# Kernel optimization log

Measured on AMD Instinct MI355X. Metric: run time of the kernel, lower is better.

Reference implementation:

```python
"""Interleaved hybrid decoder trunk: 4 pre-norm residual layers over one shared residual stream.

Layer i uses token mixer (i mod 3): 0 = sliding-window GQA with attention sinks and a
shared T5 relative-position bias, 1 = short gated convolution (LFM2 style), 2 = causal
multi-scale pooling mixer (PoolFormer style). Every layer is followed by a dense SwiGLU FFN.
16 learned meta tokens are prepended before layer 0 and dropped after the final RMSNorm.

Inputs:  x (BATCH, SEQ, D_MODEL) float32 plus parameters (see setup_inputs).
Output:  (BATCH, SEQ, D_MODEL).
"""
import math
import jax, jax.numpy as jnp
from jax import lax

D_MODEL = 1024
BATCH = 2
SEQ = 8192
DEPTH = 4

N_MIXERS = 3
N_META = 16
RMS_EPS = 1e-6
N_HEADS = 16
N_KV_HEADS = 4
HEAD_DIM = 64
GROUP = N_HEADS // N_KV_HEADS
WINDOW = 128
BLOCK = 128
N_BUCKETS = 32
MAX_DISTANCE = 128
CONV_WIDTH = 3
POOL_WINDOWS = (2, 4, 8, 16)
N_POOL_GROUPS = len(POOL_WINDOWS)
POOL_GROUP_DIM = D_MODEL // N_POOL_GROUPS
D_FF = ((8 * D_MODEL + 3 * 256 - 1) // (3 * 256)) * 256
N_ATTN = len(range(0, DEPTH, N_MIXERS))
N_CONV = len(range(1, DEPTH, N_MIXERS))
N_POOL = len(range(2, DEPTH, N_MIXERS))


def rms_norm(x, g):
    xf = x.astype(jnp.float32)
    y = xf * lax.rsqrt(jnp.mean(xf * xf, axis=-1, keepdims=True) + RMS_EPS)
    return (y * g.astype(jnp.float32)).astype(x.dtype)


def rel_bucket(dist):
    """T5 unidirectional bucket of a causal distance (query_pos - key_pos >= 0)."""
    max_exact = N_BUCKETS // 2
    d = jnp.maximum(dist, 0)
    df = jnp.maximum(d, 1).astype(jnp.float32)
    large = max_exact + (jnp.log(df / max_exact) / math.log(MAX_DISTANCE / max_exact)
                         * (N_BUCKETS - max_exact)).astype(jnp.int32)
    large = jnp.minimum(large, N_BUCKETS - 1)
    return jnp.where(d < max_exact, d, large)


def rel_bias(rel_table, dist):
    """dist (...,) int -> bias (H, ...) float32."""
    b = rel_table.astype(jnp.float32)[rel_bucket(dist)]
    return jnp.moveaxis(b, -1, 0)


def sliding_window_attention(h, w_qkv, b_qkv, w_o, b_o, sinks, rel_table):
    """h (B, N_META + S, D). Real queries see all meta keys plus a causal window of 128 real keys."""
    bsz, L, _ = h.shape
    S = L - N_META
    nb = S // BLOCK
    qkv = h @ w_qkv + b_qkv
    q, k, v = jnp.split(qkv, [N_HEADS * HEAD_DIM, (N_HEADS + N_KV_HEADS) * HEAD_DIM], axis=-1)
    q = q.reshape(bsz, L, N_KV_HEADS, GROUP, HEAD_DIM) * (HEAD_DIM ** -0.5)
    k = k.reshape(bsz, L, N_KV_HEADS, HEAD_DIM)
    v = v.reshape(bsz, L, N_KV_HEADS, HEAD_DIM)
    qm, qr = q[:, :N_META], q[:, N_META:]
    km, kr = k[:, :N_META], k[:, N_META:]
    vm, vr = v[:, :N_META], v[:, N_META:]
    sink = sinks.astype(jnp.float32).reshape(N_KV_HEADS, GROUP)

    im = jnp.arange(N_META)
    dist_mm = im[:, None] - im[None, :]
    s_mm = jnp.einsum('bqkgd,bmkd->bkgqm', qm, km).astype(jnp.float32)
    s_mm = s_mm + rel_bias(rel_table, dist_mm).reshape(N_KV_HEADS, GROUP, N_META, N_META)
    s_mm = jnp.where(dist_mm >= 0, s_mm, -jnp.inf)
    sink_mm = jnp.broadcast_to(sink[None, :, :, None, None], s_mm.shape[:-1] + (1,))
    p_mm = jax.nn.softmax(jnp.concatenate([s_mm, sink_mm], axis=-1), axis=-1)[..., :N_META]
    o_m = jnp.einsum('bkgqm,bmkd->bqkgd', p_mm.astype(v.dtype), vm)
    o_m = o_m.reshape(bsz, N_META, N_HEADS * HEAD_DIM)

    qb = qr.reshape(bsz, nb, BLOCK, N_KV_HEADS, GROUP, HEAD_DIM)
    kb = jnp.pad(kr, ((0, 0), (BLOCK, 0), (0, 0), (0, 0))).reshape(bsz, nb + 1, BLOCK, N_KV_HEADS, HEAD_DIM)
    vb = jnp.pad(vr, ((0, 0), (BLOCK, 0), (0, 0), (0, 0))).reshape(bsz, nb + 1, BLOCK, N_KV_HEADS, HEAD_DIM)
    k_band = jnp.concatenate([kb[:, :-1], kb[:, 1:]], axis=2)
    v_band = jnp.concatenate([vb[:, :-1], vb[:, 1:]], axis=2)

    iq = jnp.arange(BLOCK)[:, None]
    jk = jnp.arange(2 * BLOCK)[None, :]
    dist_band = BLOCK + iq - jk
    blk = jnp.arange(nb)[:, None, None]
    valid = (dist_band >= 0) & (dist_band < WINDOW) & ((blk > 0) | (jk >= BLOCK))
    bias_band = rel_bias(rel_table, dist_band).reshape(N_KV_HEADS, GROUP, BLOCK, 2 * BLOCK)

    qpos = N_META + jnp.arange(nb)[:, None] * BLOCK + jnp.arange(BLOCK)[None, :]
    dist_meta = qpos[:, :, None] - im[None, None, :]
    bias_meta = jnp.moveaxis(rel_bias(rel_table, dist_meta), 0, 1)
    bias_meta = bias_meta.reshape(nb, N_KV_HEADS, GROUP, BLOCK, N_META)

    s_band = jnp.einsum('bnqkgd,bnskd->bnkgqs', qb, k_band).astype(jnp.float32) + bias_band
    s_band = jnp.where(valid[None, :, None, None], s_band, -jnp.inf)
    s_meta = jnp.einsum('bnqkgd,bmkd->bnkgqm', qb, km).astype(jnp.float32) + bias_meta[None]
    sink_b = jnp.broadcast_to(sink[None, None, :, :, None, None], s_band.shape[:-1] + (1,))
    p = jax.nn.softmax(jnp.concatenate([s_meta, s_band, sink_b], axis=-1), axis=-1)
    p_meta = p[..., :N_META].astype(v.dtype)
    p_band = p[..., N_META:N_META + 2 * BLOCK].astype(v.dtype)
    o_r = (jnp.einsum('bnkgqm,bmkd->bnqkgd', p_meta, vm)
           + jnp.einsum('bnkgqs,bnskd->bnqkgd', p_band, v_band))
    o_r = o_r.reshape(bsz, S, N_HEADS * HEAD_DIM)

    o = jnp.concatenate([o_m, o_r], axis=1)
    return o @ w_o + b_o


def short_conv_mixer(h, w_in, conv_w, w_out):
    """y = W_out( B * conv_w3( C * u ) ), [B, C, u] = W_in h; causal depthwise width-3 conv."""
    L = h.shape[1]
    gate_b, gate_c, u = jnp.split(h @ w_in, 3, axis=-1)
    z = gate_c * u
    zp = jnp.pad(z, ((0, 0), (CONV_WIDTH - 1, 0), (0, 0)))
    conv = sum(conv_w[t] * zp[:, t:t + L] for t in range(CONV_WIDTH))
    return (gate_b * conv) @ w_out


def pooling_mixer(h, w_pool, scale):
    """Four channel groups: trailing mean over 2/4/8/16 positions minus the token, per-group linear, per-channel scale."""
    bsz, L, D = h.shape
    hf = h.astype(jnp.float32).reshape(bsz, L, N_POOL_GROUPS, POOL_GROUP_DIM)
    cs = jnp.pad(lax.cumsum(hf, axis=1), ((0, 0), (1, 0), (0, 0), (0, 0)))
    t = jnp.arange(L)[:, None]
    win = jnp.array(POOL_WINDOWS, dtype=jnp.int32)[None, :]
    lo = jnp.maximum(t + 1 - win, 0)
    count = jnp.minimum(win, t + 1).astype(jnp.float32)
    lower = cs[:, lo, jnp.arange(N_POOL_GROUPS)[None, :], :]
    mix = (cs[:, 1:] - lower) / count[None, :, :, None] - hf
    out = jnp.einsum('blgc,gcd->blgd', mix.astype(h.dtype), w_pool).reshape(bsz, L, D)
    return out * scale


def swiglu(h, w_gate, w_up, w_down):
    return (jax.nn.silu(h @ w_gate) * (h @ w_up)) @ w_down


def setup_inputs(seed: int = 0) -> dict:
    key = jax.random.key(seed)
    ks = jax.random.split(key, 20)
    f32 = jnp.float32
    qkv_out = (N_HEADS + 2 * N_KV_HEADS) * HEAD_DIM
    nrm = lambda k, shape, s: jax.random.normal(k, shape, f32) * s
    return {
        "x": nrm(ks[0], (BATCH, SEQ, D_MODEL), 1.0),
        "meta_tokens": nrm(ks[1], (N_META, D_MODEL), 1.0),
        "rel_bias_table": nrm(ks[2], (N_BUCKETS, N_HEADS), 0.5),
        "norm_mix": 1.0 + nrm(ks[3], (DEPTH, D_MODEL), 0.02),
        "norm_ffn": 1.0 + nrm(ks[4], (DEPTH, D_MODEL), 0.02),
        "norm_final": 1.0 + nrm(ks[5], (D_MODEL,), 0.02),
        "attn_w_qkv": nrm(ks[6], (N_ATTN, D_MODEL, qkv_out), D_MODEL ** -0.5),
        "attn_b_qkv": nrm(ks[7], (N_ATTN, qkv_out), 0.02),
        "attn_w_o": nrm(ks[8], (N_ATTN, N_HEADS * HEAD_DIM, D_MODEL), (N_HEADS * HEAD_DIM) ** -0.5),
        "attn_b_o": nrm(ks[9], (N_ATTN, D_MODEL), 0.02),
        "attn_sinks": nrm(ks[10], (N_ATTN, N_HEADS), 1.0),
        "conv_w_in": nrm(ks[11], (N_CONV, D_MODEL, 3 * D_MODEL), D_MODEL ** -0.5),
        "conv_w": nrm(ks[12], (N_CONV, CONV_WIDTH, D_MODEL), CONV_WIDTH ** -0.5),
        "conv_w_out": nrm(ks[13], (N_CONV, D_MODEL, D_MODEL), D_MODEL ** -0.5),
        "pool_w": nrm(ks[14], (N_POOL, N_POOL_GROUPS, POOL_GROUP_DIM, POOL_GROUP_DIM), POOL_GROUP_DIM ** -0.5),
        "pool_scale": 1.0 + nrm(ks[15], (N_POOL, D_MODEL), 0.1),
        "ffn_w_gate": nrm(ks[16], (DEPTH, D_MODEL, D_FF), D_MODEL ** -0.5),
        "ffn_w_up": nrm(ks[17], (DEPTH, D_MODEL, D_FF), D_MODEL ** -0.5),
        "ffn_w_down": nrm(ks[18], (DEPTH, D_FF, D_MODEL), D_FF ** -0.5),
    }


def reference(x, meta_tokens, rel_bias_table, norm_mix, norm_ffn, norm_final,
              attn_w_qkv, attn_b_qkv, attn_w_o, attn_b_o, attn_sinks,
              conv_w_in, conv_w, conv_w_out,
              pool_w, pool_scale,
              ffn_w_gate, ffn_w_up, ffn_w_down):
    bsz = x.shape[0]
    meta = jnp.broadcast_to(meta_tokens.astype(x.dtype)[None], (bsz, N_META, D_MODEL))
    h = jnp.concatenate([meta, x], axis=1)
    for i in range(DEPTH):
        kind, j = i % N_MIXERS, i // N_MIXERS
        a = rms_norm(h, norm_mix[i])
        if kind == 0:
            m = sliding_window_attention(a, attn_w_qkv[j], attn_b_qkv[j], attn_w_o[j], attn_b_o[j],
                                         attn_sinks[j], rel_bias_table)
        elif kind == 1:
            m = short_conv_mixer(a, conv_w_in[j], conv_w[j], conv_w_out[j])
        else:
            m = pooling_mixer(a, pool_w[j], pool_scale[j])
        h = h + m.astype(h.dtype)
        h = h + swiglu(rms_norm(h, norm_ffn[i]), ffn_w_gate[i], ffn_w_up[i], ffn_w_down[i])
    h = rms_norm(h, norm_final)
    return h[:, N_META:]
```

## Files before the change

kernel.hip:

```cpp
#include <hip/hip_runtime.h>
#include <cstdio>
#include <cstdint>

#ifndef MK_N_LAUNCHES
#define MK_N_LAUNCHES 1
#endif

#define LAS __attribute__((address_space(3)))
#define GAS __attribute__((address_space(1)))
typedef unsigned short bf16_t;
typedef short bf16x8 __attribute__((ext_vector_type(8)));
typedef short s16x4 __attribute__((ext_vector_type(4)));
typedef float f32x2 __attribute__((ext_vector_type(2)));
typedef float f32x4 __attribute__((ext_vector_type(4)));
typedef float f32x16 __attribute__((ext_vector_type(16)));
typedef unsigned u32x2 __attribute__((ext_vector_type(2)));
typedef unsigned u32x4 __attribute__((ext_vector_type(4)));
typedef __bf16 bf16x2_t __attribute__((ext_vector_type(2)));

constexpr int D = 1024, NB = 2, S = 8192, NMETA = 16, LSEQ = S + NMETA;
constexpr int MR = NB * S;
constexpr int MT = MR + NB * NMETA;
constexpr int MP = 65 * 256;
constexpr int NH = 16, NKV = 4, HD = 64, NQKV = 1536, FF = 2816;
constexpr float EPS = 1e-6f;
constexpr float LOG2E = 1.4426950408889634f;
constexpr float QSCALE = 0.125f * LOG2E;
constexpr int NWAVES = 8, NTHR = 512;

constexpr size_t MiB = 1u << 20;
constexpr size_t WS_CTL = 0, CTL_ZERO_BYTES = 1 * MiB;
constexpr size_t WS_HMETA = 1 * MiB;
constexpr size_t WS_SSQ = 2 * MiB;
constexpr size_t WS_TB = 4 * MiB;
constexpr size_t WS_W = 5 * MiB;
constexpr size_t W_QKV = 0, W_O = 3 * MiB, W_ATT_STRIDE = 5 * MiB;
constexpr size_t W_CIN = 10 * MiB, W_COUT = 16 * MiB, W_POOL = 18 * MiB;
constexpr size_t W_FFN = 19 * MiB, W_FFN_STRIDE = 33 * MiB / 2, W_GU = 0, W_DN = 11 * MiB;
constexpr size_t WS_HB = 90 * MiB;
constexpr size_t WS_BIG = 123 * MiB;
constexpr size_t BIG_QKV = 0, BIG_O = 49 * MiB;
constexpr size_t BIG_GB = 0, BIG_Z = 33 * MiB, BIG_G = 66 * MiB;
constexpr size_t WS_END = 256 * MiB;
static_assert(W_FFN + 4 * W_FFN_STRIDE <= 85 * MiB && WS_W + 85 * MiB <= WS_HB, "weights");
static_assert(WS_HB + (size_t)MP * D * 2 <= WS_BIG && WS_BIG + (size_t)MP * FF * 2 <= WS_END, "ws map");

constexpr int CW_BAR = 4096;

constexpr int RING_BYTES = 131072;
constexpr int LDSCTL_OFF = RING_BYTES, MISC_OFF = LDSCTL_OFF + 320;
constexpr int LDS_BYTES = 147456;

__device__ __forceinline__ unsigned cvtpk(float lo, float hi) { f32x2 v = {lo, hi}; bf16x2_t b = __builtin_convertvector(v, bf16x2_t); return __builtin_bit_cast(unsigned, b); }
__device__ __forceinline__ float bf2f(unsigned short u) { return __builtin_bit_cast(float, (unsigned)u << 16); }
__device__ __forceinline__ float wave_sum(float v) {
#pragma unroll
    for (int o = 1; o < 64; o <<= 1) v += __shfl_xor(v, o);
    return v;
}
__device__ __forceinline__ int rowof(int b, int t) { return t < NMETA ? MR + b * NMETA + t : b * S + (t - NMETA); }
__device__ __forceinline__ int bucket_of(int dist) {
    if (dist < 16) return dist < 0 ? 0 : dist;
    int v = 16 + (int)(log2f((float)dist * 0.0625f) * (16.0f / 3.0f));
    return v > 31 ? 31 : v;
}
#define LDS_WAIT() asm volatile("s_waitcnt lgkmcnt(0)" ::: "memory")
#define VM_WAIT() asm volatile("s_waitcnt vmcnt(0)" ::: "memory")

namespace pg8 {
constexpr int BM = 256, BK = 64, HALF = 128, HTB = HALF * BK * 2, STAGE_BYTES = 8 * HTB, NXCD = 8, WGM = 8;
__host__ __device__ __forceinline__ int lds_byte(int r, int c) { const int st = (r >> 4) * 2 + (c >> 5), rr = r & 15, cc = c & 31, ob = rr * 64 + cc * 2; return st * 1024 + (ob ^ (((ob >> 9) & 1) << 5)); }
__host__ __device__ __forceinline__ void stage_rc(int b, int& R, int& C) { const int st = b / 1024, sb = b % 1024, swz = sb ^ (((sb >> 9) & 1) << 5); R = (st >> 1) * 16 + swz / 64; C = (st & 1) * 32 + (swz % 64) / 2; }
__host__ __device__ __forceinline__ int perm32(int rho) { const int n = rho >> 4, i = rho & 15; return 8 * (i >> 2) + 4 * n + (i & 3); }

struct Unit { int pm, pn; };
struct Gemm { const bf16_t* A; const bf16_t* Bt; int lda, ldb, K, a_pn_off; };

struct StaticOrder {
    int nM, nN, nwg, G, c;
    __device__ void init(int nM_, int nN_, int G_, int c_) { nM = nM_; nN = nN_; nwg = nM * nN; G = G_; c = c_; }
    __device__ bool next(int i, Unit& u) const {
        const long L = (long)i * G + c; if (L >= nwg) return false;
        int wgid = (int)L; { const int q = nwg / NXCD, r = nwg % NXCD, xcd = wgid % NXCD, off = wgid / NXCD; wgid = (xcd < r ? xcd * (q + 1) : r * (q + 1) + (xcd - r) * q) + off; }
        const int nig = WGM * nN, gid = wgid / nig, fm = gid * WGM, gsz = (nM - fm) < WGM ? (nM - fm) : WGM;
        u.pm = fm + ((wgid % nig) % gsz); u.pn = (wgid % nig) / gsz; return true;
    }
};

__device__ __forceinline__ float rstd_of(const float* ssq, int row) {
    const f32x4* p = (const f32x4*)(ssq + (size_t)row * 16);
    const f32x4 a = p[0], b = p[1], c = p[2], d = p[3];
    const float s = ((a[0] + a[1]) + (a[2] + a[3])) + ((b[0] + b[1]) + (b[2] + b[3])) + ((c[0] + c[1]) + (c[2] + c[3])) + ((d[0] + d[1]) + (d[2] + d[3]));
    return __builtin_amdgcn_rsqf(s * (1.0f / D) + EPS);
}

struct EpiQKV {
    static constexpr bool PERM = true;
    bf16_t* O; const float* bias; const float* ssq;
    __device__ __forceinline__ void operator()(const f32x4 (&acc)[2][2][4][2], const Unit& u, int wr, int wc, int fr, int fq) const {
        const int row0 = u.pm * BM + wr * 64 + fr, col0 = u.pn * BM + wc * 32 + 8 * fq;
        const float sc = u.pn < 4 ? QSCALE : 1.0f;
        f32x4 bv[2][2];
#pragma unroll
        for (int bj = 0; bj < 2; ++bj)
#pragma unroll
            for (int n = 0; n < 2; ++n) bv[bj][n] = *(const f32x4*)(bias + col0 + bj * HALF + 4 * n);
#pragma unroll
        for (int ai = 0; ai < 2; ++ai)
#pragma unroll
            for (int m = 0; m < 4; ++m) {
                const int row = row0 + ai * HALF + m * 16; const float rs = rstd_of(ssq, row);
                bf16_t* rowp = O + (size_t)row * NQKV + col0;
#pragma unroll
                for (int bj = 0; bj < 2; ++bj) {
                    const f32x4 v0 = (acc[ai][bj][m][0] * rs + bv[bj][0]) * sc, v1 = (acc[ai][bj][m][1] * rs + bv[bj][1]) * sc;
                    u32x4 w; w.x = cvtpk(v0[0], v0[1]); w.y = cvtpk(v0[2], v0[3]); w.z = cvtpk(v1[0], v1[1]); w.w = cvtpk(v1[2], v1[3]);
                    *(u32x4*)(rowp + bj * HALF) = w;
                }
            }
    }
};
__device__ __forceinline__ float silu_mul(float g, float u) { return g * __builtin_amdgcn_rcpf(1.0f + __builtin_amdgcn_exp2f(-g * LOG2E)) * u; }
struct EpiSwiGLU {
    static constexpr bool PERM = true;
    bf16_t* O; const float* ssq;
    __device__ __forceinline__ void operator()(const f32x4 (&acc)[2][2][4][2], const Unit& u, int wr, int wc, int fr, int fq) const {
        const int row0 = u.pm * BM + wr * 64 + fr, col0 = u.pn * HALF + wc * 32 + 8 * fq;
#pragma unroll
        for (int ai = 0; ai < 2; ++ai)
#pragma unroll
            for (int m = 0; m < 4; ++m) {
                const int row = row0 + ai * HALF + m * 16; const float rs = rstd_of(ssq, row);
                const f32x4 g0 = acc[ai][0][m][0] * rs, g1 = acc[ai][0][m][1] * rs, u0 = acc[ai][1][m][0] * rs, u1 = acc[ai][1][m][1] * rs;
                u32x4 w; w.x = cvtpk(silu_mul(g0[0], u0[0]), silu_mul(g0[1], u0[1])); w.y = cvtpk(silu_mul(g0[2], u0[2]), silu_mul(g0[3], u0[3]));
                w.z = cvtpk(silu_mul(g1[0], u1[0]), silu_mul(g1[1], u1[1])); w.w = cvtpk(silu_mul(g1[2], u1[2]), silu_mul(g1[3], u1[3]));
                *(u32x4*)(O + (size_t)row * FF + col0) = w;
            }
    }
};
struct EpiConvIn {
    static constexpr bool PERM = true;
    bf16_t* GB; bf16_t* Z; const float* ssq;
    __device__ __forceinline__ void operator()(const f32x4 (&acc)[2][2][4][2], const Unit& u, int wr, int wc, int fr, int fq) const {
        const int row0 = u.pm * BM + wr * 64 + fr;
        if (u.pn < 4) {
            const int col0 = u.pn * BM + wc * 32 + 8 * fq;
#pragma unroll
            for (int ai = 0; ai < 2; ++ai)
#pragma unroll
                for (int m = 0; m < 4; ++m) {
                    const int row = row0 + ai * HALF + m * 16; const float rs = rstd_of(ssq, row);
                    bf16_t* rowp = GB + (size_t)row * D + col0;
#pragma unroll
                    for (int bj = 0; bj < 2; ++bj) {
                        const f32x4 v0 = acc[ai][bj][m][0] * rs, v1 = acc[ai][bj][m][1] * rs;
                        u32x4 w; w.x = cvtpk(v0[0], v0[1]); w.y = cvtpk(v0[2], v0[3]); w.z = cvtpk(v1[0], v1[1]); w.w = cvtpk(v1[2], v1[3]);
                        *(u32x4*)(rowp + bj * HALF) = w;
                    }
                }
        } else {
            const int col0 = (u.pn - 4) * HALF + wc * 32 + 8 * fq;
#pragma unroll
            for (int ai = 0; ai < 2; ++ai)
#pragma unroll
                for (int m = 0; m < 4; ++m) {
                    const int row = row0 + ai * HALF + m * 16; const float rs = rstd_of(ssq, row); const float r2 = rs * rs;
                    const f32x4 z0 = acc[ai][0][m][0] * acc[ai][1][m][0] * r2, z1 = acc[ai][0][m][1] * acc[ai][1][m][1] * r2;
                    u32x4 w; w.x = cvtpk(z0[0], z0[1]); w.y = cvtpk(z0[2], z0[3]); w.z = cvtpk(z1[0], z1[1]); w.w = cvtpk(z1[2], z1[3]);
                    *(u32x4*)(Z + (size_t)row * D + col0) = w;
                }
        }
    }
};
struct EpiResid {
    static constexpr bool PERM = false;
    const float* base_real; const float* base_meta; float* out_real; float* out_meta; bf16_t* HB; float* ssq; const float* bias; const float* cscale;
    __device__ __forceinline__ void operator()(const f32x4 (&acc)[2][2][4][2], const Unit& u, int wr, int wc, int fr, int fq) const {
        const int col0 = u.pn * BM + wc * 32 + 4 * fq;
        const bool meta = u.pm >= 64;
        const float* base = meta ? base_meta - (size_t)MR * D : base_real;
        float* out = meta ? out_meta - (size_t)MR * D : out_real;
        f32x4 bv[2][2], cs[2][2];
#pragma unroll
        for (int bj = 0; bj < 2; ++bj)
#pragma unroll
            for (int n = 0; n < 2; ++n) {
                bv[bj][n] = bias ? *(const f32x4*)(bias + col0 + bj * HALF + n * 16) : (f32x4){0.f, 0.f, 0.f, 0.f};
                cs[bj][n] = cscale ? *(const f32x4*)(cscale + col0 + bj * HALF + n * 16) : (f32x4){1.f, 1.f, 1.f, 1.f};
            }
#pragma unroll
        for (int ai = 0; ai < 2; ++ai)
#pragma unroll
            for (int m = 0; m < 4; ++m) {
                const int row = u.pm * BM + ai * HALF + wr * 64 + m * 16 + fr; const size_t off = (size_t)row * D + col0;
                float q = 0.f;
#pragma unroll
                for (int bj = 0; bj < 2; ++bj)
#pragma unroll
                    for (int n = 0; n < 2; ++n) {
                        const f32x4 bs = *(const f32x4*)(base + off + bj * HALF + n * 16);
                        const f32x4 v = bs + (acc[ai][bj][m][n] + bv[bj][n]) * cs[bj][n];
                        *(f32x4*)(out + off + bj * HALF + n * 16) = v;
                        u32x2 w; w.x = cvtpk(v[0], v[1]); w.y = cvtpk(v[2], v[3]);
                        *(u32x2*)(HB + off + bj * HALF + n * 16) = w;
                        q += (v[0] * v[0] + v[1] * v[1]) + (v[2] * v[2] + v[3] * v[3]);
                    }
                q += __shfl_xor(q, 16); q += __shfl_xor(q, 32);
                if (fq == 0) ssq[(size_t)row * 16 + u.pn * 4 + wc] = q;
            }
    }
};

template <class Epi>
__device__ __forceinline__ void gemm_phase(LAS unsigned char* lds, const Gemm g, const StaticOrder& S, const Epi& E, const int tid) {
    const int wid = __builtin_amdgcn_readfirstlane(tid >> 6), lane = tid & 63, wr = wid >> 2, wc = wid & 3, fr = lane & 15, fq = lane >> 4;
    const int K = g.K, nt = K / BK;
    unsigned voffA[2], voffB[2];
#pragma unroll
    for (int i = 0; i < 2; ++i) { int R, C; stage_rc(tid * 16 + i * 8192, R, C); const int Rb = Epi::PERM ? ((R & ~31) + perm32(R & 31)) : R;
        voffA[i] = (unsigned)(R * g.lda + C) * 2u; voffB[i] = (unsigned)(Rb * g.ldb + C) * 2u; }
    const size_t kstep = (size_t)(BK * 2);
    const size_t hstepA = (size_t)HALF * g.lda * 2, hstepB = (size_t)HALF * g.ldb * 2;
    const size_t tstepA = 2 * hstepA, tstepB = 2 * hstepB;
    const size_t pnoffA = (size_t)g.a_pn_off * 2;
    const unsigned ldsw = (unsigned)wid * 1024u;
    const int aoff = lds_byte(wr * 64 + fr, fq * 8), boff = lds_byte(wc * 32 + fr, fq * 8);
#define PG8_SA(b, h) (((b) * 2 + (h)) * HTB)
#define PG8_SB(b, h) ((4 + (b) * 2 + (h)) * HTB)
#define PG8_STAGE(bufoff, gbase, voff) do { _Pragma("unroll") for (int _i = 0; _i < 2; ++_i) \
        __builtin_amdgcn_global_load_lds((const unsigned*)((const char*)(gbase) + (voff)[_i]), (LAS unsigned*)(lds + (bufoff) + ldsw + _i * 8192), 16, 0, 0); } while (0)
#define PG8_LDA(dst, b, h) do { _Pragma("unroll") for (int m = 0; m < 4; ++m) _Pragma("unroll") for (int k = 0; k < 2; ++k) dst[m][k] = *(const LAS bf16x8*)(lds + PG8_SA(b, h) + aoff + m * 2048 + k * 1024); } while (0)
#define PG8_LDB(dst, b, h) do { _Pragma("unroll") for (int n = 0; n < 2; ++n) _Pragma("unroll") for (int k = 0; k < 2; ++k) dst[n][k] = *(const LAS bf16x8*)(lds + PG8_SB(b, h) + boff + n * 2048 + k * 1024); } while (0)
#define PG8_MMA(ai, bj, At, Bt) do { __builtin_amdgcn_s_setprio(1); _Pragma("unroll") for (int m = 0; m < 4; ++m) _Pragma("unroll") for (int n = 0; n < 2; ++n) _Pragma("unroll") for (int k = 0; k < 2; ++k) \
        acc[ai][bj][m][n] = __builtin_amdgcn_mfma_f32_16x16x32_bf16(Bt[n][k], At[m][k], acc[ai][bj][m][n], 0, 0, 0); __builtin_amdgcn_s_setprio(0); } while (0)
#define PG8_WAIT_V(n) asm volatile("s_waitcnt vmcnt(" #n ")" ::: "memory")
#define PG8_WAIT_L(n) asm volatile("s_waitcnt lgkmcnt(" #n ")" ::: "memory")
#define PG8_BAR __builtin_amdgcn_s_barrier()
#define PG8_SCHED __builtin_amdgcn_sched_barrier(0)
    Unit cur, nxt; int ui = 0;
    if (!S.next(0, cur)) return;
    f32x4 acc[2][2][4][2];
#pragma unroll
    for (int a = 0; a < 2; ++a)
#pragma unroll
        for (int b = 0; b < 2; ++b)
#pragma unroll
            for (int m = 0; m < 4; ++m)
#pragma unroll
                for (int n = 0; n < 2; ++n) acc[a][b][m][n] = (f32x4){0.f, 0.f, 0.f, 0.f};
    bf16x8 At[4][2], B0[2][2], B1[2][2];
    const char* cA = (const char*)g.A + (size_t)cur.pm * tstepA + (size_t)cur.pn * pnoffA; const char* cB = (const char*)g.Bt + (size_t)cur.pn * tstepB;
    PG8_STAGE(PG8_SB(0, 0), cB, voffB); PG8_STAGE(PG8_SB(0, 1), cB + hstepB, voffB); PG8_STAGE(PG8_SA(0, 0), cA, voffA); PG8_STAGE(PG8_SA(0, 1), cA + hstepA, voffA);
    if (wr == 1) PG8_BAR;
    PG8_WAIT_V(2); PG8_BAR;
    PG8_STAGE(PG8_SB(1, 0), cB + kstep, voffB); PG8_STAGE(PG8_SA(1, 0), cA + kstep, voffA); PG8_STAGE(PG8_SB(1, 1), cB + hstepB + kstep, voffB);
    PG8_WAIT_V(6); PG8_BAR;
    for (;;) {
        const bool has_next = S.next(ui + 1, nxt);
        const char* nA = has_next ? (const char*)g.A + (size_t)nxt.pm * tstepA + (size_t)nxt.pn * pnoffA : cA; const char* nB = has_next ? (const char*)g.Bt + (size_t)nxt.pn * tstepB : cB;
        for (int t = 0; t < nt; t += 2) {
            const bool last = (t == nt - 2);
            const char* a1 = cA + (size_t)(t + 1) * kstep;
            const char* a2 = last ? nA : cA + (size_t)(t + 2) * kstep; const char* b2 = last ? nB : cB + (size_t)(t + 2) * kstep;
            const char* a3 = a2 + kstep; const char* b3 = b2 + kstep;
            PG8_LDB(B0, 0, 0); PG8_LDB(B1, 0, 1); PG8_SCHED; PG8_LDA(At, 0, 0); PG8_STAGE(PG8_SA(1, 1), a1 + hstepA, voffA);
            PG8_WAIT_V(8); PG8_WAIT_L(0); PG8_BAR; PG8_MMA(0, 0, At, B0); PG8_MMA(0, 1, At, B1); PG8_BAR; PG8_SCHED;
            PG8_LDA(At, 0, 1); PG8_STAGE(PG8_SB(0, 0), b2, voffB); PG8_STAGE(PG8_SB(0, 1), b2 + hstepB, voffB); PG8_STAGE(PG8_SA(0, 0), a2, voffA);
            PG8_WAIT_V(8); PG8_WAIT_L(0); PG8_BAR; PG8_MMA(1, 0, At, B0); PG8_MMA(1, 1, At, B1); PG8_BAR; PG8_SCHED;
            PG8_LDB(B0, 1, 0); PG8_LDB(B1, 1, 1); PG8_SCHED; PG8_LDA(At, 1, 0); PG8_STAGE(PG8_SA(0, 1), a2 + hstepA, voffA);
            PG8_WAIT_V(8); PG8_WAIT_L(0); PG8_BAR; PG8_MMA(0, 0, At, B0); PG8_MMA(0, 1, At, B1); PG8_BAR; PG8_SCHED;
            PG8_LDA(At, 1, 1); PG8_STAGE(PG8_SB(1, 0), b3, voffB); PG8_STAGE(PG8_SB(1, 1), b3 + hstepB, voffB); PG8_STAGE(PG8_SA(1, 0), a3, voffA);
            PG8_WAIT_V(8); PG8_WAIT_L(0); PG8_BAR; PG8_MMA(1, 0, At, B0); PG8_MMA(1, 1, At, B1); PG8_BAR; PG8_SCHED;
        }
        if (wr == 0) PG8_BAR;
        E(acc, cur, wr, wc, fr, fq);
        if (!has_next) break;
#pragma unroll
        for (int a = 0; a < 2; ++a)
#pragma unroll
            for (int b = 0; b < 2; ++b)
#pragma unroll
                for (int m = 0; m < 4; ++m)
#pragma unroll
                    for (int n = 0; n < 2; ++n) acc[a][b][m][n] = (f32x4){0.f, 0.f, 0.f, 0.f};
        cur = nxt; cA = nA; cB = nB; ++ui;
        if (wr == 1) PG8_BAR;
    }
    PG8_WAIT_V(0);
    PG8_BAR;
#undef PG8_SA
#undef PG8_SB
#undef PG8_STAGE
#undef PG8_LDA
#undef PG8_LDB
#undef PG8_MMA
#undef PG8_WAIT_V
#undef PG8_WAIT_L
#undef PG8_BAR
#undef PG8_SCHED
}
}

namespace att {
constexpr int R = 288;
constexpr int K_OFF = 0, K_BYTES = 8 * R * 16, V_OFF = K_BYTES, V_BYTES = 2 * R * 64, TB_OFF = V_OFF + V_BYTES, TOTAL = TB_OFF + 4 * 256 * 4;
static_assert(TOTAL <= RING_BYTES, "attention LDS");
__device__ __forceinline__ s16x4 vtr(const LAS unsigned char* p) { return __builtin_amdgcn_ds_read_tr16_b64_v4i16((LAS s16x4*)p); }

template <int NT, bool META>
__device__ __forceinline__ void group(const LAS unsigned char* lds, const bf16_t* qkv, bf16_t* o, float sink2, int b, int kvh, int nblk, int g, int qs, int lane) {
    const int q = lane & 31, hi = lane >> 5, hq = 4 * kvh + g;
    int row; if (META) row = MR + b * NMETA + (q < NMETA ? q : NMETA - 1); else row = b * S + nblk * 128 + 32 * qs + q;
    bf16x8 qf[4];
#pragma unroll
    for (int ds = 0; ds < 4; ++ds) qf[ds] = *(const bf16x8*)(qkv + (size_t)row * NQKV + hq * 64 + 16 * ds + 8 * hi);
    f32x16 sc[NT];
#pragma unroll
    for (int ti = 0; ti < NT; ++ti) {
        const int rb = ti == 0 ? 0 : 32 * (qs + ti);
        f32x16 a = {};
#pragma unroll
        for (int ds = 0; ds < 4; ++ds) { const bf16x8 kf = *(const LAS bf16x8*)(lds + K_OFF + (2 * ds + hi) * (R * 16) + (rb + q) * 16); a = __builtin_amdgcn_mfma_f32_32x32x16_bf16(kf, qf[ds], a, 0, 0, 0); }
        sc[ti] = a;
    }
    const LAS float* tb = (const LAS float*)(lds + TB_OFF) + g * 256;
    float mx = sink2;
    int base[16];
#pragma unroll
    for (int r = 0; r < 16; ++r) base[r] = (r & 3) + 8 * (r >> 2) + 4 * hi - q;
#pragma unroll
    for (int ti = 0; ti < NT; ++ti) {
        if (ti == 0) {
#pragma unroll
            for (int r = 0; r < 16; ++r) {
                float v = -1e30f;
                if (r < 8) {
                    const int kk = (r & 3) + 8 * (r >> 2) + 4 * hi;
                    if (META) { v = kk <= q ? sc[0][r] + tb[(q - kk) & 255] : -1e30f; }
                    else { int dist = NMETA + nblk * 128 + 32 * qs + q - kk; dist = dist > 255 ? 255 : dist; v = sc[0][r] + tb[dist]; }
                }
                sc[0][r] = v; mx = fmaxf(mx, v);
            }
        } else {
            const bool tile_ok = nblk > 0 || qs + ti - 1 >= 4;
#pragma unroll
            for (int r = 0; r < 16; ++r) {
                const float bias = tb[128 - 32 * (ti - 1) - base[r]];
                bool valid = tile_ok;
                if (ti == 1) valid = valid && base[r] >= 1;
                if (ti == 5) valid = valid && base[r] <= 0;
                const float v = valid ? sc[ti][r] + bias : -1e30f; sc[ti][r] = v; mx = fmaxf(mx, v);
            }
        }
    }
    mx = fmaxf(mx, __shfl_xor(mx, 32));
    float ls = 0.f;
#pragma unroll
    for (int ti = 0; ti < NT; ++ti)
#pragma unroll
        for (int r = 0; r < 16; ++r) { const float p = __builtin_amdgcn_exp2f(sc[ti][r] - mx); sc[ti][r] = p; ls += p; }
    ls += __shfl_xor(ls, 32); ls += __builtin_amdgcn_exp2f(sink2 - mx);
    f32x16 oT[2]; oT[0] = f32x16{}; oT[1] = f32x16{};
#pragma unroll
    for (int ti = 0; ti < NT; ++ti) {
        const int rb = ti == 0 ? 0 : 32 * (qs + ti);
#pragma unroll
        for (int s = 0; s < 2; ++s) {
            u32x4 pw; pw.x = cvtpk(sc[ti][8 * s + 0], sc[ti][8 * s + 1]); pw.y = cvtpk(sc[ti][8 * s + 2], sc[ti][8 * s + 3]); pw.z = cvtpk(sc[ti][8 * s + 4], sc[ti][8 * s + 5]); pw.w = cvtpk(sc[ti][8 * s + 6], sc[ti][8 * s + 7]);
            const bf16x8 pf = __builtin_bit_cast(bf16x8, pw);
#pragma unroll
            for (int dt = 0; dt < 2; ++dt) {
                const LAS unsigned char* vp = lds + V_OFF + dt * (R * 64) + (rb + 16 * s + 4 * hi + ((lane & 15) >> 2)) * 64 + ((lane >> 4) & 1) * 32 + (lane & 3) * 8;
                const s16x4 lo = vtr(vp), h4 = vtr(vp + 512);
                const bf16x8 vf = (bf16x8){lo[0], lo[1], lo[2], lo[3], h4[0], h4[1], h4[2], h4[3]};
                oT[dt] = __builtin_amdgcn_mfma_f32_32x32x16_bf16(vf, pf, oT[dt], 0, 0, 0);
            }
        }
    }
    const float inv = 1.0f / ls;
    if (!META || q < NMETA) {
#pragma unroll
        for (int dt = 0; dt < 2; ++dt)
#pragma unroll
            for (int rg = 0; rg < 4; ++rg) {
                u32x2 w; w.x = cvtpk(oT[dt][4 * rg + 0] * inv, oT[dt][4 * rg + 1] * inv); w.y = cvtpk(oT[dt][4 * rg + 2] * inv, oT[dt][4 * rg + 3] * inv);
                *(u32x2*)(o + (size_t)row * D + hq * 64 + 32 * dt + 8 * rg + 4 * hi) = w;
            }
    }
}

__device__ __forceinline__ void unit(LAS unsigned char* lds, const bf16_t* qkv, bf16_t* o, const float* TBg, const float* sinks, int b, int kvh, int nblk, int tid) {
    asm volatile("" : "+v"(tid));
    const int lane = tid & 63, wid = __builtin_amdgcn_readfirstlane(tid >> 6);
#pragma unroll
    for (int i = 0; i < 9; ++i) {
        const int task = tid + NTHR * i, isv = task >= 8 * R ? 1 : 0, rem = task - isv * 8 * R, row = rem >> 3, ch = rem & 7;
        int grow = -1;
        if (row < 32) { if (row < NMETA) grow = MR + b * NMETA + row; }
        else { const int jk = row - 32; if (nblk < 64 && (nblk > 0 || jk >= 128)) grow = b * S + (nblk - 1) * 128 + jk; }
        u32x4 v = (u32x4){0u, 0u, 0u, 0u};
        if (grow >= 0) v = *(const u32x4*)(qkv + (size_t)grow * NQKV + 1024 + isv * 256 + kvh * 64 + ch * 8);
        const int dst = isv ? V_OFF + (ch >> 2) * (R * 64) + row * 64 + (ch & 3) * 16 : K_OFF + ch * (R * 16) + row * 16;
        *(LAS u32x4*)(lds + dst) = v;
    }
    { LAS float* tb = (LAS float*)(lds + TB_OFF); tb[tid] = TBg[(size_t)(4 * kvh) * 256 + tid]; tb[tid + 512] = TBg[(size_t)(4 * kvh) * 256 + tid + 512]; }
    __syncthreads();
    const int g = wid >> 1;
    const float sink2 = sinks[4 * kvh + g] * LOG2E;
    if (nblk < 64) {
#pragma unroll 1
        for (int i = 0; i < 2; ++i) group<6, false>(lds, qkv, o, sink2, b, kvh, nblk, g, 2 * (wid & 1) + i, lane);
    } else if ((wid & 1) == 0) {
        group<1, true>(lds, qkv, o, sink2, b, kvh, nblk, g, 0, lane);
    }
    __syncthreads();
}
}

#define XB_TMO      128
#define XB_XCNT(j)  (256  + 64 * (j))
#define XB_XSUB(j)  (1280 + 64 * (j))
#define XB_XGEN(j)  (2304 + 64 * (j))
#define XB_TOP      3328
#define XB_TOPGEN   3392
#define XCD_BAR_WORDS 3456
#define XB_SPIN_CAP (1u << 18)
__device__ __forceinline__ unsigned xb_ld(unsigned* p)              { return __hip_atomic_load(p, __ATOMIC_RELAXED, __HIP_MEMORY_SCOPE_AGENT); }
__device__ __forceinline__ unsigned xb_add(unsigned* p, unsigned v) { return __hip_atomic_fetch_add(p, v, __ATOMIC_RELAXED, __HIP_MEMORY_SCOPE_AGENT); }
__device__ __forceinline__ unsigned xb_xcc_id() { return (unsigned)__builtin_amdgcn_s_getreg((3 << 11) | 20) & 0xFu; }
#define XB_SPIN(cond, bar) do { unsigned _sp = 0; while (cond) { __builtin_amdgcn_s_sleep(1); \
    if ((++_sp & 255u) == 0u) { if (xb_ld(&(bar)[XB_TMO])) break; if (_sp > XB_SPIN_CAP) { atomicAdd(&(bar)[XB_TMO], 1u); break; } } } } while (0)
struct XcdBarrier { unsigned* bar; unsigned x; volatile LAS unsigned* st; };
__device__ __forceinline__ XcdBarrier xcd_barrier_post(unsigned* bar, volatile LAS unsigned* st) {
    XcdBarrier b; b.bar = bar; b.x = xb_xcc_id(); b.st = st;
    if (threadIdx.x == 0) (void)xb_add(&bar[XB_XCNT(b.x)], 1u);
    return b;
}
__device__ __forceinline__ void xcd_barrier_complete(unsigned* bar, unsigned x, unsigned& nloc, unsigned& nx) {
    const unsigned G = gridDim.x * gridDim.y * gridDim.z;
    unsigned sum, cnt, mine, sp = 0u;
    for (;;) {
        sum = 0u; cnt = 0u; mine = 0u;
#pragma unroll
        for (unsigned j = 0; j < 16; ++j) { const unsigned c = xb_ld(&bar[XB_XCNT(j)]); sum += c; cnt += (c > 0u) ? 1u : 0u; mine = (j == x) ? c : mine; }
        if (sum == G) break;
        __builtin_amdgcn_s_sleep(1);
        if ((++sp & 255u) == 0u) { if (xb_ld(&bar[XB_TMO])) break; if (sp > XB_SPIN_CAP) { atomicAdd(&bar[XB_TMO], 1u); break; } }
    }
    nloc = mine > 0u ? mine : 1u; nx = cnt > 0u ? cnt : 1u;
}
__device__ __forceinline__ void xcd_barrier(const XcdBarrier& b) {
    asm volatile("s_waitcnt vmcnt(0)" ::: "memory");
    __syncthreads();
    if (threadIdx.x == 0) {
        unsigned* bar = b.bar;
        __builtin_amdgcn_s_waitcnt(0);
        unsigned nloc = b.st[0], nx = b.st[1];
        if (nloc == 0u) { xcd_barrier_complete(bar, b.x, nloc, nx); b.st[0] = nloc; b.st[1] = nx; }
        const unsigned old = xb_add(&bar[XB_XSUB(b.x)], 1u);
        const unsigned gen = old / nloc;
        if (old + 1u == (gen + 1u) * nloc) {
            __builtin_amdgcn_fence(__ATOMIC_RELEASE, "agent");
            asm volatile("s_waitcnt vmcnt(0)" ::: "memory");
            const unsigned og = xb_add(&bar[XB_TOP], 1u);
            const unsigned tg = og / nx;
            if (og + 1u == (tg + 1u) * nx) xb_add(&bar[XB_TOPGEN], 1u);
            else XB_SPIN(xb_ld(&bar[XB_TOPGEN]) == tg, bar);
            __builtin_amdgcn_fence(__ATOMIC_ACQUIRE, "agent");
            xb_add(&bar[XB_XGEN(b.x)], 1u);
            asm volatile("s_waitcnt vmcnt(0)" ::: "memory");
        } else {
            XB_SPIN(xb_ld(&bar[XB_XGEN(b.x)]) == gen, bar);
            __builtin_amdgcn_fence(__ATOMIC_ACQUIRE, "agent");
            asm volatile("s_waitcnt vmcnt(0)" ::: "memory");
        }
    }
    __syncthreads();
}

__device__ __forceinline__ void transpose_item(const float* W, int N, bf16_t* WT, int ldt, int k0, int n0, int drow0, const float* gain, LAS float* scr, int lane) {
#pragma unroll 8
    for (int i = 0; i < 32; ++i) { const int kk = 2 * i + (lane >> 5); float w = W[(size_t)(k0 + kk) * N + n0 + (lane & 31)]; if (gain) w *= gain[k0 + kk]; scr[kk * 33 + (lane & 31)] = w; }
    LDS_WAIT(); asm volatile("" ::: "memory");
    const int c = lane & 7;
#pragma unroll
    for (int j = 0; j < 4; ++j) { const int n = (lane >> 3) + 8 * j; const LAS float* s = scr + (8 * c) * 33 + n;
        u32x4 o; o.x = cvtpk(s[0 * 33], s[1 * 33]); o.y = cvtpk(s[2 * 33], s[3 * 33]); o.z = cvtpk(s[4 * 33], s[5 * 33]); o.w = cvtpk(s[6 * 33], s[7 * 33]);
        *(u32x4*)(WT + (size_t)(drow0 + n) * ldt + k0 + 8 * c) = o; }
    LDS_WAIT(); asm volatile("" ::: "memory");
}

struct Args { const float* in[19]; float* out; unsigned char* ws; int ph_lo, ph_hi; };
constexpr int N_PHASES = 21;

__global__ void __launch_bounds__(NTHR, 2) mega_fwd(Args args) {
    extern __shared__ __attribute__((aligned(16))) unsigned char lds_raw[];
    LAS unsigned char* lds = (LAS unsigned char*)lds_raw;
    const int G = gridDim.x, bx = blockIdx.x;
    const int vcu = (G % 8 == 0) ? (bx % 8) * (G / 8) + bx / 8 : bx;
    for (int u = threadIdx.x; u < (LDS_BYTES - LDSCTL_OFF) / 4; u += NTHR) ((LAS unsigned*)(lds + LDSCTL_OFF))[u] = 0u;
    __syncthreads();
    XcdBarrier bar; bar.bar = (unsigned*)(args.ws + WS_CTL) + CW_BAR; bar.x = 0; bar.st = nullptr;
    if (MK_N_LAUNCHES == 1) bar = xcd_barrier_post((unsigned*)(args.ws + WS_CTL) + CW_BAR, (volatile LAS unsigned*)(lds + MISC_OFF) + 8);

    for (int ph = args.ph_lo; ph < args.ph_hi; ++ph) {
        int tid = threadIdx.x; asm volatile("" : "+v"(tid));
        unsigned long long zoff = 0; asm volatile("" : "+s"(zoff));
        unsigned char* ws = args.ws + zoff;
        const int lane = tid & 63, wave = __builtin_amdgcn_readfirstlane(tid >> 6);
        const float* x = args.in[0]; const float* meta_tok = args.in[1]; const float* rel_table = args.in[2];
        const float* norm_mix = args.in[3]; const float* norm_ffn = args.in[4]; const float* norm_final = args.in[5];
        const float* bqkv = args.in[7]; const float* bo = args.in[9]; const float* sinks = args.in[10];
        const float* conv_w = args.in[12]; const float* pool_scale = args.in[15];
        float* dout = args.out;
        float* hmeta = (float*)(ws + WS_HMETA); float* ssq = (float*)(ws + WS_SSQ); float* TB = (float*)(ws + WS_TB);
        bf16_t* HB = (bf16_t*)(ws + WS_HB); unsigned char* wts = ws + WS_W; unsigned char* big = ws + WS_BIG;
        const int gw = vcu * NWAVES + wave, NGW = G * NWAVES;
        const int gtid = vcu * NTHR + tid, NGT = G * NTHR;
        if (ph == 0) {
            LAS float* scr = (LAS float*)(lds + wave * 16384);
            constexpr int I_ATT = 768 + 512, I_CONV = 1536 + 512, I_POOL = 128, I_FFN = 3 * 1408, NITEMS = 2 * I_ATT + I_CONV + I_POOL + 4 * I_FFN;
            for (int it = gw; it < NITEMS; it += NGW) {
                int r = it;
                if (r < 2 * I_ATT) {
                    const int j = r / I_ATT; r -= j * I_ATT; unsigned char* wl = wts + j * W_ATT_STRIDE;
                    if (r < 768) { const int kb = r / 48, nb = r % 48; transpose_item(args.in[6] + (size_t)j * D * NQKV, NQKV, (bf16_t*)(wl + W_QKV), D, 64 * kb, 32 * nb, 32 * nb, norm_mix + (size_t)(3 * j) * D, scr, lane); }
                    else { r -= 768; const int kb = r / 32, nb = r % 32; transpose_item(args.in[8] + (size_t)j * D * D, D, (bf16_t*)(wl + W_O), D, 64 * kb, 32 * nb, 32 * nb, nullptr, scr, lane); }
                    continue;
                }
                r -= 2 * I_ATT;
                if (r < I_CONV) {
                    if (r < 1536) { const int kb = r / 96, nb = r % 96, n0 = 32 * nb; int drow;
                        if (n0 < 1024) drow = n0; else { const int c = (n0 - 1024) & 1023, isu = n0 >= 2048 ? 1 : 0; drow = 1024 + 256 * (c >> 7) + 128 * isu + (c & 127); }
                        transpose_item(args.in[11], 3 * D, (bf16_t*)(wts + W_CIN), D, 64 * kb, n0, drow, norm_mix + (size_t)1 * D, scr, lane); }
                    else { r -= 1536; const int kb = r / 32, nb = r % 32; transpose_item(args.in[13], D, (bf16_t*)(wts + W_COUT), D, 64 * kb, 32 * nb, 32 * nb, nullptr, scr, lane); }
                    continue;
                }
                r -= I_CONV;
                if (r < I_POOL) { const int gi = r / 32; r -= gi * 32; const int kb = r / 8, nb = r % 8;
                    transpose_item(args.in[14] + (size_t)gi * 256 * 256, 256, (bf16_t*)(wts + W_POOL), 256, 64 * kb, 32 * nb, gi * 256 + 32 * nb, nullptr, scr, lane); continue; }
                r -= I_POOL;
                { const int i = r / I_FFN; r -= i * I_FFN; unsigned char* wl = wts + W_FFN + i * W_FFN_STRIDE;
                  if (r < 2816) { const int isu = r >= 1408 ? 1 : 0; r -= isu * 1408; const int kb = r / 88, nb = r % 88, n0 = 32 * nb;
                      transpose_item(args.in[16 + isu] + (size_t)i * D * FF, FF, (bf16_t*)(wl + W_GU), D, 64 * kb, n0, 256 * (n0 >> 7) + 128 * isu + (n0 & 127), norm_ffn + (size_t)i * D, scr, lane); }
                  else { r -= 2816; const int kb = r / 32, nb = r % 32; transpose_item(args.in[18] + (size_t)i * FF * D, D, (bf16_t*)(wl + W_DN), FF, 64 * kb, 32 * nb, 32 * nb, nullptr, scr, lane); } }
            }
            for (int i = gtid; i < NH * 256; i += NGT) { const int h = i >> 8, dist = i & 255; TB[i] = rel_table[bucket_of(dist) * NH + h] * LOG2E; }
            for (int r = gw; r < MT; r += NGW) {
                const float* src = r < MR ? x + (size_t)r * D : meta_tok + (size_t)((r - MR) & (NMETA - 1)) * D;
                const f32x4* xr = (const f32x4*)src + lane; f32x4 v[4]; float s = 0.f;
#pragma unroll
                for (int j = 0; j < 4; ++j) { v[j] = xr[64 * j]; s += (v[j][0] * v[j][0] + v[j][1] * v[j][1]) + (v[j][2] * v[j][2] + v[j][3] * v[j][3]); }
                s = wave_sum(s);
                u32x2* o8 = (u32x2*)(HB + (size_t)r * D) + lane;
#pragma unroll
                for (int j = 0; j < 4; ++j) { u32x2 w; w.x = cvtpk(v[j][0], v[j][1]); w.y = cvtpk(v[j][2], v[j][3]); o8[64 * j] = w; }
                if (r >= MR) { f32x4* hm = (f32x4*)(hmeta + (size_t)(r - MR) * D) + lane;
#pragma unroll
                    for (int j = 0; j < 4; ++j) hm[64 * j] = v[j]; }
                if (lane < 16) ssq[(size_t)r * 16 + lane] = lane == 0 ? s : 0.f;
            }
        } else if (ph == 20) {
            for (int r = gw; r < MR; r += NGW) {
                float p = lane < 16 ? ssq[(size_t)r * 16 + lane] : 0.f; p = wave_sum(p);
                const float rs = 1.0f / sqrtf(p * (1.0f / D) + EPS);
                f32x4* xr = (f32x4*)(dout + (size_t)r * D) + lane; const f32x4* gr = (const f32x4*)norm_final + lane;
#pragma unroll
                for (int j = 0; j < 4; ++j) { f32x4 v = xr[64 * j]; const f32x4 gg = gr[64 * j]; xr[64 * j] = v * rs * gg; }
            }
        } else {
            const int li = ph <= 5 ? 0 : (ph <= 10 ? 1 : (ph <= 14 ? 2 : 3));
            const int first = li == 0 ? 1 : (li == 1 ? 6 : (li == 2 ? 11 : 15));
            const int last = li == 0 ? 5 : (li == 1 ? 10 : (li == 2 ? 14 : 19));
            unsigned char* wffn = wts + W_FFN + li * W_FFN_STRIDE;
            if (ph == last - 1) {
                pg8::Gemm g{HB, (const bf16_t*)(wffn + W_GU), D, D, D, 0}; pg8::StaticOrder So; So.init(65, 22, G, bx);
                pg8::EpiSwiGLU E{(bf16_t*)big, ssq};
                pg8::gemm_phase<pg8::EpiSwiGLU>(lds, g, So, E, tid);
            } else if (ph == last) {
                pg8::Gemm g{(const bf16_t*)big, (const bf16_t*)(wffn + W_DN), FF, FF, FF, 0}; pg8::StaticOrder So; So.init(65, 4, G, bx);
                pg8::EpiResid E{dout, hmeta, dout, hmeta, HB, ssq, nullptr, nullptr};
                pg8::gemm_phase<pg8::EpiResid>(lds, g, So, E, tid);
            } else if (li == 0 || li == 3) {
                const int j = li == 0 ? 0 : 1; unsigned char* wl = wts + j * W_ATT_STRIDE;
                bf16_t* qkv = (bf16_t*)(big + BIG_QKV); bf16_t* ob = (bf16_t*)(big + BIG_O);
                if (ph == first) {
                    pg8::Gemm g{HB, (const bf16_t*)(wl + W_QKV), D, D, D, 0}; pg8::StaticOrder So; So.init(65, 6, G, bx);
                    pg8::EpiQKV E{qkv, bqkv + (size_t)j * NQKV, ssq};
                    pg8::gemm_phase<pg8::EpiQKV>(lds, g, So, E, tid);
                } else if (ph == first + 1) {
                    for (int ui = vcu; ui < NB * NKV * 65; ui += G) {
                        const int nblk = ui % 65, bk = ui / 65;
                        att::unit(lds, qkv, ob, TB, sinks + (size_t)j * NH, bk >> 2, bk & 3, nblk, tid);
                    }
                } else {
                    pg8::Gemm g{ob, (const bf16_t*)(wl + W_O), D, D, D, 0}; pg8::StaticOrder So; So.init(65, 4, G, bx);
                    pg8::EpiResid E{li == 0 ? x : dout, hmeta, dout, hmeta, HB, ssq, bo + (size_t)j * D, nullptr};
                    pg8::gemm_phase<pg8::EpiResid>(lds, g, So, E, tid);
                }
            } else if (li == 1) {
                bf16_t* GBb = (bf16_t*)(big + BIG_GB); bf16_t* Zb = (bf16_t*)(big + BIG_Z); bf16_t* Gb = (bf16_t*)(big + BIG_G);
                if (ph == first) {
                    pg8::Gemm g{HB, (const bf16_t*)(wts + W_CIN), D, D, D, 0}; pg8::StaticOrder So; So.init(65, 12, G, bx);
                    pg8::EpiConvIn E{GBb, Zb, ssq};
                    pg8::gemm_phase<pg8::EpiConvIn>(lds, g, So, E, tid);
                } else if (ph == first + 1) {
                    for (int it = gtid; it < MT * 128; it += NGT) {
                        const int r = it >> 7, c8 = (it & 127) * 8;
                        int r1, r2;
                        if (r < MR) { const int s = r & (S - 1), b = r >> 13; r1 = s >= 1 ? r - 1 : MR + b * NMETA + 15; r2 = s >= 2 ? r - 2 : MR + b * NMETA + 14 + s; }
                        else { const int m = (r - MR) & 15; r1 = m >= 1 ? r - 1 : -1; r2 = m >= 2 ? r - 2 : -1; }
                        const u32x4 z0 = *(const u32x4*)(Zb + (size_t)r * D + c8);
                        u32x4 z1 = (u32x4){0u, 0u, 0u, 0u}, z2 = (u32x4){0u, 0u, 0u, 0u};
                        if (r1 >= 0) z1 = *(const u32x4*)(Zb + (size_t)r1 * D + c8);
                        if (r2 >= 0) z2 = *(const u32x4*)(Zb + (size_t)r2 * D + c8);
                        const u32x4 gb = *(const u32x4*)(GBb + (size_t)r * D + c8);
                        const float* w0 = conv_w + c8; const float* w1 = conv_w + D + c8; const float* w2 = conv_w + 2 * D + c8;
                        u32x4 ov;
#pragma unroll
                        for (int e = 0; e < 4; ++e) {
                            const unsigned a0 = z0[e], a1 = z1[e], a2 = z2[e], ag = gb[e];
                            const float lo = bf2f((unsigned short)(ag & 0xffffu)) * (w2[2 * e] * bf2f((unsigned short)(a0 & 0xffffu)) + w1[2 * e] * bf2f((unsigned short)(a1 & 0xffffu)) + w0[2 * e] * bf2f((unsigned short)(a2 & 0xffffu)));
                            const float hi = bf2f((unsigned short)(ag >> 16)) * (w2[2 * e + 1] * bf2f((unsigned short)(a0 >> 16)) + w1[2 * e + 1] * bf2f((unsigned short)(a1 >> 16)) + w0[2 * e + 1] * bf2f((unsigned short)(a2 >> 16)));
                            ov[e] = cvtpk(lo, hi);
                        }
                        *(u32x4*)(Gb + (size_t)r * D + c8) = ov;
                    }
                } else {
                    pg8::Gemm g{Gb, (const bf16_t*)(wts + W_COUT), D, D, D, 0}; pg8::StaticOrder So; So.init(65, 4, G, bx);
                    pg8::EpiResid E{dout, hmeta, dout, hmeta, HB, ssq, nullptr, nullptr};
                    pg8::gemm_phase<pg8::EpiResid>(lds, g, So, E, tid);
                }
            } else {
                bf16_t* MIX = (bf16_t*)big;
                if (ph == first) {
                    LAS float* rsl = (LAS float*)lds;
                    const float* gmix = norm_mix + (size_t)2 * D;
                    for (int ui = vcu; ui < NB * 129; ui += G) {
                        const int b = ui / 129, t0 = (ui % 129) * 64;
                        __syncthreads();
                        if (tid < 79) { const int t = t0 - 15 + tid; float rs = 0.f;
                            if (t >= 0 && t < LSEQ) { const int row = rowof(b, t); const f32x4* p = (const f32x4*)(ssq + (size_t)row * 16); const f32x4 a = p[0], bb = p[1], c = p[2], d = p[3];
                                const float s = ((a[0] + a[1]) + (a[2] + a[3])) + ((bb[0] + bb[1]) + (bb[2] + bb[3])) + ((c[0] + c[1]) + (c[2] + c[3])) + ((d[0] + d[1]) + (d[2] + d[3]));
                                rs = 1.0f / sqrtf(s * (1.0f / D) + EPS); }
                            rsl[tid] = rs; }
                        __syncthreads();
                        const int c = 2 * tid, win = 2 << (c >> 8);
                        const f32x2 gg = *(const f32x2*)(gmix + c);
#define POOL_A(t) ({ const int _t = (t); f32x2 _a = (f32x2){0.f, 0.f}; if (_t >= 0) { const int _row = rowof(b, _t); const float* _hp = _row < MR ? dout + (size_t)_row * D : hmeta + (size_t)(_row - MR) * D; \
                            const f32x2 _h = *(const f32x2*)(_hp + c); const float _rs = rsl[_t - (t0 - 15)]; _a = _h * _rs * gg; } _a; })
                        f32x2 Ssum = (f32x2){0.f, 0.f};
                        for (int jj = 1; jj < win; ++jj) Ssum += POOL_A(t0 - jj);
                        const int tend = t0 + 64 < LSEQ ? t0 + 64 : LSEQ;
                        for (int t = t0; t < tend; ++t) {
                            const f32x2 at = POOL_A(t); Ssum += at;
                            const int cnt = win < t + 1 ? win : t + 1; const float ic = 1.0f / (float)cnt;
                            const f32x2 mx = Ssum * ic - at;
                            *(unsigned*)(MIX + (size_t)rowof(b, t) * D + c) = cvtpk(mx[0], mx[1]);
                            Ssum -= POOL_A(t - win + 1);
                        }
#undef POOL_A
                    }
                    __syncthreads();
                } else {
                    pg8::Gemm g{MIX, (const bf16_t*)(wts + W_POOL), D, 256, 256, 256}; pg8::StaticOrder So; So.init(65, 4, G, bx);
                    pg8::EpiResid E{dout, hmeta, dout, hmeta, HB, ssq, nullptr, pool_scale};
                    pg8::gemm_phase<pg8::EpiResid>(lds, g, So, E, tid);
                }
            }
        }
        if (MK_N_LAUNCHES == 1 && ph + 1 < args.ph_hi) xcd_barrier(bar);
    }
}

extern "C" void kernel_launch(void* const* d_in, const int* in_sizes, int n_in, void* d_out, int out_size, void* d_ws, size_t ws_size, hipStream_t stream) {
    static int grid = 0;
    if (grid == 0) {
        if (n_in != 19 || out_size != MR * D || ws_size < WS_END) { fprintf(stderr, "kernel_launch: unexpected shapes (n_in %d out %d ws %zu)\n", n_in, out_size, ws_size); grid = -1; return; }
        int dev = 0, cus = 0, per_cu = 0;
        if (hipGetDevice(&dev) != hipSuccess || hipDeviceGetAttribute(&cus, hipDeviceAttributeMultiprocessorCount, dev) != hipSuccess) { grid = -1; return; }
        if (hipFuncSetAttribute((const void*)mega_fwd, hipFuncAttributeMaxDynamicSharedMemorySize, LDS_BYTES) != hipSuccess) { fprintf(stderr, "kernel_launch: hipFuncSetAttribute failed\n"); grid = -1; return; }
        if (hipOccupancyMaxActiveBlocksPerMultiprocessor(&per_cu, (const void*)mega_fwd, NTHR, LDS_BYTES) != hipSuccess || per_cu < 1) { fprintf(stderr, "kernel_launch: occupancy query says %d blocks/CU\n", per_cu); }
        (void)hipGetLastError();
        grid = cus;
    }
    if (grid < 0) return;
    if (hipMemsetAsync((char*)d_ws + WS_CTL, 0, CTL_ZERO_BYTES, stream) != hipSuccess) { fprintf(stderr, "kernel_launch: memset failed\n"); return; }
    Args a{};
    for (int i = 0; i < 19; ++i) a.in[i] = (const float*)d_in[i];
    a.out = (float*)d_out; a.ws = (unsigned char*)d_ws;
    if (MK_N_LAUNCHES == 1) {
        a.ph_lo = 0; a.ph_hi = N_PHASES;
        hipLaunchKernelGGL(mega_fwd, dim3(grid), dim3(NTHR), LDS_BYTES, stream, a);
    } else {
        for (int ph = 0; ph < N_PHASES; ++ph) { a.ph_lo = ph; a.ph_hi = ph + 1; hipLaunchKernelGGL(mega_fwd, dim3(grid), dim3(NTHR), LDS_BYTES, stream, a); }
    }
}
```

Measured before the change: 2.366 ms.

## Split meta-token rows into small MFMA tasks and keep residual stream in bf16

```diff
diff --git a/kernel.hip b/kernel.hip
--- a/kernel.hip
+++ b/kernel.hip
@@ -4,6 +4,12 @@
 
 #ifndef MK_N_LAUNCHES
 #define MK_N_LAUNCHES 1
+#endif
+#ifndef PROBE_MASK
+#define PROBE_MASK 0u
+#endif
+#ifndef PROBE_XBAR
+#define PROBE_XBAR 0
 #endif
 
 #define LAS __attribute__((address_space(3)))
@@ -20,7 +26,7 @@
 
 constexpr int D = 1024, NB = 2, S = 8192, NMETA = 16, LSEQ = S + NMETA;
 constexpr int MR = NB * S;
-constexpr int MT = MR + NB * NMETA;
+constexpr int MT = MR + NMETA;
 constexpr int MP = 65 * 256;
 constexpr int NH = 16, NKV = 4, HD = 64, NQKV = 1536, FF = 2816;
 constexpr float EPS = 1e-6f;
@@ -32,6 +38,7 @@
 constexpr size_t WS_CTL = 0, CTL_ZERO_BYTES = 1 * MiB;
 constexpr size_t WS_HMETA = 1 * MiB;
 constexpr size_t WS_SSQ = 2 * MiB;
+constexpr size_t WS_SSQM = 3 * MiB + 512 * 1024;
 constexpr size_t WS_TB = 4 * MiB;
 constexpr size_t WS_W = 5 * MiB;
 constexpr size_t W_QKV = 0, W_O = 3 * MiB, W_ATT_STRIDE = 5 * MiB;
@@ -58,7 +65,7 @@
     for (int o = 1; o < 64; o <<= 1) v += __shfl_xor(v, o);
     return v;
 }
-__device__ __forceinline__ int rowof(int b, int t) { return t < NMETA ? MR + b * NMETA + t : b * S + (t - NMETA); }
+__device__ __forceinline__ int rowof(int b, int t) { return t < NMETA ? MR + t : b * S + (t - NMETA); }
 __device__ __forceinline__ int bucket_of(int dist) {
     if (dist < 16) return dist < 0 ? 0 : dist;
     int v = 16 + (int)(log2f((float)dist * 0.0625f) * (16.0f / 3.0f));
@@ -174,12 +181,9 @@
 };
 struct EpiResid {
     static constexpr bool PERM = false;
-    const float* base_real; const float* base_meta; float* out_real; float* out_meta; bf16_t* HB; float* ssq; const float* bias; const float* cscale;
+    const bf16_t* HBi; bf16_t* HBo; float* fout; float* ssq; const float* bias; const float* cscale; int rmask;
     __device__ __forceinline__ void operator()(const f32x4 (&acc)[2][2][4][2], const Unit& u, int wr, int wc, int fr, int fq) const {
         const int col0 = u.pn * BM + wc * 32 + 4 * fq;
-        const bool meta = u.pm >= 64;
-        const float* base = meta ? base_meta - (size_t)MR * D : base_real;
-        float* out = meta ? out_meta - (size_t)MR * D : out_real;
         f32x4 bv[2][2], cs[2][2];
 #pragma unroll
         for (int bj = 0; bj < 2; ++bj)
@@ -188,26 +192,41 @@
                 bv[bj][n] = bias ? *(const f32x4*)(bias + col0 + bj * HALF + n * 16) : (f32x4){0.f, 0.f, 0.f, 0.f};
                 cs[bj][n] = cscale ? *(const f32x4*)(cscale + col0 + bj * HALF + n * 16) : (f32x4){1.f, 1.f, 1.f, 1.f};
             }
-#pragma unroll
-        for (int ai = 0; ai < 2; ++ai)
-#pragma unroll
-            for (int m = 0; m < 4; ++m) {
-                const int row = u.pm * BM + ai * HALF + wr * 64 + m * 16 + fr; const size_t off = (size_t)row * D + col0;
-                float q = 0.f;
+        const size_t off0 = (size_t)(u.pm * BM + wr * 64 + fr) * D + col0;
+        u32x2 cur[2][2], nxt[2][2];
+#pragma unroll
+        for (int bj = 0; bj < 2; ++bj)
+#pragma unroll
+            for (int n = 0; n < 2; ++n) cur[bj][n] = *(const u32x2*)(HBi + off0 + bj * HALF + n * 16);
+#pragma unroll
+        for (int gi = 0; gi < 8; ++gi) {
+            const int ai = gi >> 2, m = gi & 3;
+            if (gi < 7) { const size_t offn = off0 + (size_t)(((gi + 1) >> 2) * HALF + ((gi + 1) & 3) * 16) * D;
 #pragma unroll
                 for (int bj = 0; bj < 2; ++bj)
 #pragma unroll
-                    for (int n = 0; n < 2; ++n) {
-                        const f32x4 bs = *(const f32x4*)(base + off + bj * HALF + n * 16);
-                        const f32x4 v = bs + (acc[ai][bj][m][n] + bv[bj][n]) * cs[bj][n];
-                        *(f32x4*)(out + off + bj * HALF + n * 16) = v;
-                        u32x2 w; w.x = cvtpk(v[0], v[1]); w.y = cvtpk(v[2], v[3]);
-                        *(u32x2*)(HB + off + bj * HALF + n * 16) = w;
-                        q += (v[0] * v[0] + v[1] * v[1]) + (v[2] * v[2] + v[3] * v[3]);
-                    }
-                q += __shfl_xor(q, 16); q += __shfl_xor(q, 32);
-                if (fq == 0) ssq[(size_t)row * 16 + u.pn * 4 + wc] = q;
-            }
+                    for (int n = 0; n < 2; ++n) nxt[bj][n] = *(const u32x2*)(HBi + offn + bj * HALF + n * 16); }
+            const int srow = (u.pm * BM + ai * HALF + wr * 64 + m * 16 + fr) & rmask; const size_t soff = (size_t)srow * D + col0;
+            float q = 0.f;
+#pragma unroll
+            for (int bj = 0; bj < 2; ++bj)
+#pragma unroll
+                for (int n = 0; n < 2; ++n) {
+                    const u32x2 hb = cur[bj][n];
+                    const f32x4 h4 = (f32x4){__builtin_bit_cast(float, hb.x << 16), __builtin_bit_cast(float, hb.x & 0xffff0000u), __builtin_bit_cast(float, hb.y << 16), __builtin_bit_cast(float, hb.y & 0xffff0000u)};
+                    const f32x4 v = h4 + (acc[ai][bj][m][n] + bv[bj][n]) * cs[bj][n];
+                    if (fout) *(f32x4*)(fout + soff + bj * HALF + n * 16) = v;
+                    u32x2 w; w.x = cvtpk(v[0], v[1]); w.y = cvtpk(v[2], v[3]);
+                    *(u32x2*)(HBo + soff + bj * HALF + n * 16) = w;
+                    q += (v[0] * v[0] + v[1] * v[1]) + (v[2] * v[2] + v[3] * v[3]);
+                }
+            q += __shfl_xor(q, 16); q += __shfl_xor(q, 32);
+            if (fq == 0) ssq[(size_t)srow * 16 + u.pn * 4 + wc] = q;
+#pragma unroll
+            for (int bj = 0; bj < 2; ++bj)
+#pragma unroll
+                for (int n = 0; n < 2; ++n) cur[bj][n] = nxt[bj][n];
+        }
     }
 };
 
@@ -310,7 +329,7 @@
 template <int NT, bool META>
 __device__ __forceinline__ void group(const LAS unsigned char* lds, const bf16_t* qkv, bf16_t* o, float sink2, int b, int kvh, int nblk, int g, int qs, int lane) {
     const int q = lane & 31, hi = lane >> 5, hq = 4 * kvh + g;
-    int row; if (META) row = MR + b * NMETA + (q < NMETA ? q : NMETA - 1); else row = b * S + nblk * 128 + 32 * qs + q;
+    int row; if (META) row = MR + (q < NMETA ? q : NMETA - 1); else row = b * S + nblk * 128 + 32 * qs + q;
     bf16x8 qf[4];
 #pragma unroll
     for (int ds = 0; ds < 4; ++ds) qf[ds] = *(const bf16x8*)(qkv + (size_t)row * NQKV + hq * 64 + 16 * ds + 8 * hi);
@@ -396,7 +415,7 @@
     for (int i = 0; i < 9; ++i) {
         const int task = tid + NTHR * i, isv = task >= 8 * R ? 1 : 0, rem = task - isv * 8 * R, row = rem >> 3, ch = rem & 7;
         int grow = -1;
-        if (row < 32) { if (row < NMETA) grow = MR + b * NMETA + row; }
+        if (row < 32) { if (row < NMETA) grow = MR + row; }
         else { const int jk = row - 32; if (nblk < 64 && (nblk > 0 || jk >= 128)) grow = b * S + (nblk - 1) * 128 + jk; }
         u32x4 v = (u32x4){0u, 0u, 0u, 0u};
         if (grow >= 0) v = *(const u32x4*)(qkv + (size_t)grow * NQKV + 1024 + isv * 256 + kvh * 64 + ch * 8);
@@ -414,6 +433,77 @@
         group<1, true>(lds, qkv, o, sink2, b, kvh, nblk, g, 0, lane);
     }
     __syncthreads();
+}
+}
+
+namespace meta {
+__device__ __forceinline__ bf16_t tobf(float v) { return (bf16_t)(cvtpk(v, 0.f) & 0xffffu); }
+__device__ __forceinline__ void rstd4(const float* ssqm, int lane, float (&rs)[4]) {
+    const f32x4* p = (const f32x4*)(ssqm + (lane & 15) * 64 + (lane >> 4) * 16);
+    const f32x4 a = p[0], b = p[1], c = p[2], d = p[3];
+    float s = ((a[0] + a[1]) + (a[2] + a[3])) + ((b[0] + b[1]) + (b[2] + b[3])) + ((c[0] + c[1]) + (c[2] + c[3])) + ((d[0] + d[1]) + (d[2] + d[3]));
+    s += __shfl_xor(s, 16); s += __shfl_xor(s, 32);
+    const float r = __builtin_amdgcn_rsqf(s * (1.0f / D) + EPS);
+#pragma unroll
+    for (int reg = 0; reg < 4; ++reg) rs[reg] = __shfl(r, 4 * (lane >> 4) + reg);
+}
+template <int NBF>
+__device__ __forceinline__ void mma16(const bf16_t* A, int lda, const bf16_t* B0, const bf16_t* B1, int ldb, int K, f32x4& c0, f32x4& c1, int lane) {
+    const int r = lane & 15, kq = lane >> 4;
+    const bf16_t* ap = A + (size_t)r * lda + 8 * kq; const bf16_t* bp0 = B0 + (size_t)r * ldb + 8 * kq; const bf16_t* bp1 = B1 + (size_t)r * ldb + 8 * kq;
+    for (int k = 0; k < K; k += 256) {
+        bf16x8 a[8], b0[8], b1[8];
+#pragma unroll
+        for (int u = 0; u < 8; ++u) { a[u] = *(const bf16x8*)(ap + k + 32 * u); b0[u] = *(const bf16x8*)(bp0 + k + 32 * u); if (NBF == 2) b1[u] = *(const bf16x8*)(bp1 + k + 32 * u); }
+#pragma unroll
+        for (int u = 0; u < 8; ++u) { c0 = __builtin_amdgcn_mfma_f32_16x16x32_bf16(a[u], b0[u], c0, 0, 0, 0); if (NBF == 2) c1 = __builtin_amdgcn_mfma_f32_16x16x32_bf16(a[u], b1[u], c1, 0, 0, 0); }
+    }
+}
+__device__ __forceinline__ void task_qkv(int task, const bf16_t* HB, const bf16_t* Wt, const float* bias, const float* ssqm, bf16_t* qkv, int lane) {
+    const int n0 = 16 * task; f32x4 c0 = {0.f, 0.f, 0.f, 0.f}, c1 = c0;
+    mma16<1>(HB + (size_t)MR * D, D, Wt + (size_t)n0 * D, Wt, D, D, c0, c1, lane);
+    float rs[4]; rstd4(ssqm, lane, rs);
+    const int n = n0 + (lane & 15); const float bv = bias[n], sc = n0 < 1024 ? QSCALE : 1.0f;
+#pragma unroll
+    for (int reg = 0; reg < 4; ++reg) { const int row = 4 * (lane >> 4) + reg; qkv[(size_t)(MR + row) * NQKV + n] = tobf((c0[reg] * rs[reg] + bv) * sc); }
+}
+__device__ __forceinline__ void task_gu(int task, const bf16_t* HB, const bf16_t* Wgu, const float* ssqm, bf16_t* act, int lane) {
+    const int c = 16 * task; f32x4 c0 = {0.f, 0.f, 0.f, 0.f}, c1 = c0;
+    const bf16_t* B0 = Wgu + (size_t)(256 * (c >> 7) + (c & 127)) * D;
+    mma16<2>(HB + (size_t)MR * D, D, B0, B0 + (size_t)128 * D, D, D, c0, c1, lane);
+    float rs[4]; rstd4(ssqm, lane, rs);
+#pragma unroll
+    for (int reg = 0; reg < 4; ++reg) { const int row = 4 * (lane >> 4) + reg; act[(size_t)(MR + row) * FF + c + (lane & 15)] = tobf(pg8::silu_mul(c0[reg] * rs[reg], c1[reg] * rs[reg])); }
+}
+__device__ __forceinline__ void task_cin(int task, const bf16_t* HB, const bf16_t* Wcin, const float* ssqm, bf16_t* GB, bf16_t* Z, int lane) {
+    f32x4 c0 = {0.f, 0.f, 0.f, 0.f}, c1 = c0; float rs[4];
+    if (task < 64) {
+        const int n0 = 16 * task;
+        mma16<1>(HB + (size_t)MR * D, D, Wcin + (size_t)n0 * D, Wcin, D, D, c0, c1, lane);
+        rstd4(ssqm, lane, rs);
+#pragma unroll
+        for (int reg = 0; reg < 4; ++reg) { const int row = 4 * (lane >> 4) + reg; GB[(size_t)(MR + row) * D + n0 + (lane & 15)] = tobf(c0[reg] * rs[reg]); }
+    } else {
+        const int c = 16 * (task - 64);
+        const bf16_t* B0 = Wcin + (size_t)(1024 + 256 * (c >> 7) + (c & 127)) * D;
+        mma16<2>(HB + (size_t)MR * D, D, B0, B0 + (size_t)128 * D, D, D, c0, c1, lane);
+        rstd4(ssqm, lane, rs);
+#pragma unroll
+        for (int reg = 0; reg < 4; ++reg) { const int row = 4 * (lane >> 4) + reg; Z[(size_t)(MR + row) * D + c + (lane & 15)] = tobf(c0[reg] * c1[reg] * rs[reg] * rs[reg]); }
+    }
+}
+__device__ __forceinline__ void task_res(int task, const bf16_t* A, int lda, int a_pn_off, const bf16_t* Wt, int ldb, int K, const float* bias, const float* cscale, float* hmeta, bf16_t* HB, float* ssqm, int lane) {
+    const int n0 = 16 * task; f32x4 c0 = {0.f, 0.f, 0.f, 0.f}, c1 = c0;
+    mma16<1>(A + (size_t)MR * lda + (size_t)(n0 >> 8) * a_pn_off, lda, Wt + (size_t)n0 * ldb, Wt, ldb, K, c0, c1, lane);
+    const int n = n0 + (lane & 15); const float bv = bias ? bias[n] : 0.f, cs = cscale ? cscale[n] : 1.0f;
+#pragma unroll
+    for (int reg = 0; reg < 4; ++reg) {
+        const int row = 4 * (lane >> 4) + reg;
+        const float v = hmeta[(size_t)row * D + n] + (c0[reg] + bv) * cs;
+        hmeta[(size_t)row * D + n] = v; HB[(size_t)(MR + row) * D + n] = tobf(v);
+        float q = v * v; q += __shfl_xor(q, 1); q += __shfl_xor(q, 2); q += __shfl_xor(q, 4); q += __shfl_xor(q, 8);
+        if ((lane & 15) == 0) ssqm[row * 64 + task] = q;
+    }
 }
 }
 
@@ -479,7 +569,7 @@
 }
 
 __device__ __forceinline__ void transpose_item(const float* W, int N, bf16_t* WT, int ldt, int k0, int n0, int drow0, const float* gain, LAS float* scr, int lane) {
-#pragma unroll 8
+#pragma unroll
     for (int i = 0; i < 32; ++i) { const int kk = 2 * i + (lane >> 5); float w = W[(size_t)(k0 + kk) * N + n0 + (lane & 31)]; if (gain) w *= gain[k0 + kk]; scr[kk * 33 + (lane & 31)] = w; }
     LDS_WAIT(); asm volatile("" ::: "memory");
     const int c = lane & 7;
@@ -503,21 +593,27 @@
     XcdBarrier bar; bar.bar = (unsigned*)(args.ws + WS_CTL) + CW_BAR; bar.x = 0; bar.st = nullptr;
     if (MK_N_LAUNCHES == 1) bar = xcd_barrier_post((unsigned*)(args.ws + WS_CTL) + CW_BAR, (volatile LAS unsigned*)(lds + MISC_OFF) + 8);
 
+#define IDS() int tid = threadIdx.x; asm volatile("" : "+v"(tid)); const int lane = tid & 63, wave = __builtin_amdgcn_readfirstlane(tid >> 6); \
+    const int gw = vcu * NWAVES + wave, NGW = G * NWAVES, gtid = vcu * NTHR + tid, NGT = G * NTHR, mw = (G - 1 - bx) * NWAVES + wave; \
+    (void)lane; (void)gw; (void)NGW; (void)gtid; (void)NGT; (void)mw
+
     for (int ph = args.ph_lo; ph < args.ph_hi; ++ph) {
-        int tid = threadIdx.x; asm volatile("" : "+v"(tid));
         unsigned long long zoff = 0; asm volatile("" : "+s"(zoff));
         unsigned char* ws = args.ws + zoff;
-        const int lane = tid & 63, wave = __builtin_amdgcn_readfirstlane(tid >> 6);
         const float* x = args.in[0]; const float* meta_tok = args.in[1]; const float* rel_table = args.in[2];
         const float* norm_mix = args.in[3]; const float* norm_ffn = args.in[4]; const float* norm_final = args.in[5];
         const float* bqkv = args.in[7]; const float* bo = args.in[9]; const float* sinks = args.in[10];
         const float* conv_w = args.in[12]; const float* pool_scale = args.in[15];
         float* dout = args.out;
-        float* hmeta = (float*)(ws + WS_HMETA); float* ssq = (float*)(ws + WS_SSQ); float* TB = (float*)(ws + WS_TB);
+        float* hmeta = (float*)(ws + WS_HMETA); float* ssq = (float*)(ws + WS_SSQ); float* ssqm = (float*)(ws + WS_SSQM); float* TB = (float*)(ws + WS_TB);
         bf16_t* HB = (bf16_t*)(ws + WS_HB); unsigned char* wts = ws + WS_W; unsigned char* big = ws + WS_BIG;
-        const int gw = vcu * NWAVES + wave, NGW = G * NWAVES;
-        const int gtid = vcu * NTHR + tid, NGT = G * NTHR;
+        const int nrep = ((PROBE_MASK >> ph) & 1u) ? 2 : 1;
+        for (int prep = 0; prep < nrep; ++prep) {
+        const bool dry = prep + 1 < nrep;
+        bf16_t* r_hb = dry ? (bf16_t*)(ws + 229 * MiB) : HB; float* r_ssq = dry ? (float*)(ws + 237 * MiB) : ssq; const int r_mask = dry ? 4095 : -1;
+        float* r_fout = ph == 19 ? (dry ? (float*)(ws + 213 * MiB) : dout) : nullptr;
         if (ph == 0) {
+            IDS();
             LAS float* scr = (LAS float*)(lds + wave * 16384);
             constexpr int I_ATT = 768 + 512, I_CONV = 1536 + 512, I_POOL = 128, I_FFN = 3 * 1408, NITEMS = 2 * I_ATT + I_CONV + I_POOL + 4 * I_FFN;
             for (int it = gw; it < NITEMS; it += NGW) {
@@ -546,27 +642,40 @@
                   else { r -= 2816; const int kb = r / 32, nb = r % 32; transpose_item(args.in[18] + (size_t)i * FF * D, D, (bf16_t*)(wl + W_DN), FF, 64 * kb, 32 * nb, 32 * nb, nullptr, scr, lane); } }
             }
             for (int i = gtid; i < NH * 256; i += NGT) { const int h = i >> 8, dist = i & 255; TB[i] = rel_table[bucket_of(dist) * NH + h] * LOG2E; }
-            for (int r = gw; r < MT; r += NGW) {
-                const float* src = r < MR ? x + (size_t)r * D : meta_tok + (size_t)((r - MR) & (NMETA - 1)) * D;
-                const f32x4* xr = (const f32x4*)src + lane; f32x4 v[4]; float s = 0.f;
-#pragma unroll
-                for (int j = 0; j < 4; ++j) { v[j] = xr[64 * j]; s += (v[j][0] * v[j][0] + v[j][1] * v[j][1]) + (v[j][2] * v[j][2] + v[j][3] * v[j][3]); }
-                s = wave_sum(s);
-                u32x2* o8 = (u32x2*)(HB + (size_t)r * D) + lane;
-#pragma unroll
-                for (int j = 0; j < 4; ++j) { u32x2 w; w.x = cvtpk(v[j][0], v[j][1]); w.y = cvtpk(v[j][2], v[j][3]); o8[64 * j] = w; }
-                if (r >= MR) { f32x4* hm = (f32x4*)(hmeta + (size_t)(r - MR) * D) + lane;
-#pragma unroll
-                    for (int j = 0; j < 4; ++j) hm[64 * j] = v[j]; }
-                if (lane < 16) ssq[(size_t)r * 16 + lane] = lane == 0 ? s : 0.f;
+            for (int r0 = gw * 4; r0 < MT; r0 += NGW * 4) {
+                f32x4 v[4][4];
+#pragma unroll
+                for (int q = 0; q < 4; ++q) { const int r = r0 + q; const float* src = r < MR ? x + (size_t)r * D : meta_tok + (size_t)(r - MR) * D; const f32x4* xr = (const f32x4*)src + lane;
+#pragma unroll
+                    for (int j = 0; j < 4; ++j) v[q][j] = xr[64 * j]; }
+#pragma unroll
+                for (int q = 0; q < 4; ++q) { const int r = r0 + q; float s = 0.f;
+#pragma unroll
+                    for (int j = 0; j < 4; ++j) s += (v[q][j][0] * v[q][j][0] + v[q][j][1] * v[q][j][1]) + (v[q][j][2] * v[q][j][2] + v[q][j][3] * v[q][j][3]);
+                    s = wave_sum(s);
+                    u32x2* o8 = (u32x2*)(HB + (size_t)r * D) + lane;
+#pragma unroll
+                    for (int j = 0; j < 4; ++j) { u32x2 w; w.x = cvtpk(v[q][j][0], v[q][j][1]); w.y = cvtpk(v[q][j][2], v[q][j][3]); o8[64 * j] = w; }
+                    if (r >= MR) { f32x4* hm = (f32x4*)(hmeta + (size_t)(r - MR) * D) + lane;
+#pragma unroll
+                        for (int j = 0; j < 4; ++j) hm[64 * j] = v[q][j]; }
+                    if (r < MR) { if (lane < 16) ssq[(size_t)r * 16 + lane] = lane == 0 ? s : 0.f; } else ssqm[(r - MR) * 64 + lane] = lane == 0 ? s : 0.f; }
             }
         } else if (ph == 20) {
-            for (int r = gw; r < MR; r += NGW) {
-                float p = lane < 16 ? ssq[(size_t)r * 16 + lane] : 0.f; p = wave_sum(p);
-                const float rs = 1.0f / sqrtf(p * (1.0f / D) + EPS);
-                f32x4* xr = (f32x4*)(dout + (size_t)r * D) + lane; const f32x4* gr = (const f32x4*)norm_final + lane;
-#pragma unroll
-                for (int j = 0; j < 4; ++j) { f32x4 v = xr[64 * j]; const f32x4 gg = gr[64 * j]; xr[64 * j] = v * rs * gg; }
+            IDS();
+            for (int r0 = gw * 4; r0 < MR; r0 += NGW * 4) {
+                f32x4 v[4][4]; float p[4];
+#pragma unroll
+                for (int q = 0; q < 4; ++q) { const int r = r0 + q; p[q] = lane < 16 ? ssq[(size_t)r * 16 + lane] : 0.f; const f32x4* xr = (const f32x4*)(dout + (size_t)r * D) + lane;
+#pragma unroll
+                    for (int j = 0; j < 4; ++j) v[q][j] = xr[64 * j]; }
+                const f32x4* gr = (const f32x4*)norm_final + lane; f32x4 gg[4];
+#pragma unroll
+                for (int j = 0; j < 4; ++j) gg[j] = gr[64 * j];
+#pragma unroll
+                for (int q = 0; q < 4; ++q) { const float rs = 1.0f / sqrtf(wave_sum(p[q]) * (1.0f / D) + EPS); f32x4* xr = (f32x4*)(dout + (size_t)(r0 + q) * D) + lane;
+#pragma unroll
+                    for (int j = 0; j < 4; ++j) xr[64 * j] = v[q][j] * rs * gg[j]; }
             }
         } else {
             const int li = ph <= 5 ? 0 : (ph <= 10 ? 1 : (ph <= 14 ? 2 : 3));
@@ -574,41 +683,47 @@
             const int last = li == 0 ? 5 : (li == 1 ? 10 : (li == 2 ? 14 : 19));
             unsigned char* wffn = wts + W_FFN + li * W_FFN_STRIDE;
             if (ph == last - 1) {
-                pg8::Gemm g{HB, (const bf16_t*)(wffn + W_GU), D, D, D, 0}; pg8::StaticOrder So; So.init(65, 22, G, bx);
-                pg8::EpiSwiGLU E{(bf16_t*)big, ssq};
-                pg8::gemm_phase<pg8::EpiSwiGLU>(lds, g, So, E, tid);
+                { IDS(); pg8::Gemm g{HB, (const bf16_t*)(wffn + W_GU), D, D, D, 0}; pg8::StaticOrder So; So.init(64, 22, G, bx);
+                  pg8::EpiSwiGLU E{(bf16_t*)big, ssq};
+                  pg8::gemm_phase<pg8::EpiSwiGLU>(lds, g, So, E, tid); }
+                { IDS(); for (int task = mw; task < 176; task += NGW) meta::task_gu(task, HB, (const bf16_t*)(wffn + W_GU), ssqm, (bf16_t*)big, lane); }
             } else if (ph == last) {
-                pg8::Gemm g{(const bf16_t*)big, (const bf16_t*)(wffn + W_DN), FF, FF, FF, 0}; pg8::StaticOrder So; So.init(65, 4, G, bx);
-                pg8::EpiResid E{dout, hmeta, dout, hmeta, HB, ssq, nullptr, nullptr};
-                pg8::gemm_phase<pg8::EpiResid>(lds, g, So, E, tid);
+                { IDS(); pg8::Gemm g{(const bf16_t*)big, (const bf16_t*)(wffn + W_DN), FF, FF, FF, 0}; pg8::StaticOrder So; So.init(64, 4, G, bx);
+                  pg8::EpiResid E{HB, r_hb, r_fout, r_ssq, nullptr, nullptr, r_mask};
+                  pg8::gemm_phase<pg8::EpiResid>(lds, g, So, E, tid); }
+                if (!dry) { IDS(); for (int task = mw; task < 64; task += NGW) meta::task_res(task, (const bf16_t*)big, FF, 0, (const bf16_t*)(wffn + W_DN), FF, FF, nullptr, nullptr, hmeta, HB, ssqm, lane); }
             } else if (li == 0 || li == 3) {
                 const int j = li == 0 ? 0 : 1; unsigned char* wl = wts + j * W_ATT_STRIDE;
                 bf16_t* qkv = (bf16_t*)(big + BIG_QKV); bf16_t* ob = (bf16_t*)(big + BIG_O);
                 if (ph == first) {
-                    pg8::Gemm g{HB, (const bf16_t*)(wl + W_QKV), D, D, D, 0}; pg8::StaticOrder So; So.init(65, 6, G, bx);
-                    pg8::EpiQKV E{qkv, bqkv + (size_t)j * NQKV, ssq};
-                    pg8::gemm_phase<pg8::EpiQKV>(lds, g, So, E, tid);
+                    { IDS(); pg8::Gemm g{HB, (const bf16_t*)(wl + W_QKV), D, D, D, 0}; pg8::StaticOrder So; So.init(64, 6, G, bx);
+                      pg8::EpiQKV E{qkv, bqkv + (size_t)j * NQKV, ssq};
+                      pg8::gemm_phase<pg8::EpiQKV>(lds, g, So, E, tid); }
+                    { IDS(); for (int task = mw; task < 96; task += NGW) meta::task_qkv(task, HB, (const bf16_t*)(wl + W_QKV), bqkv + (size_t)j * NQKV, ssqm, qkv, lane); }
                 } else if (ph == first + 1) {
-                    for (int ui = vcu; ui < NB * NKV * 65; ui += G) {
-                        const int nblk = ui % 65, bk = ui / 65;
-                        att::unit(lds, qkv, ob, TB, sinks + (size_t)j * NH, bk >> 2, bk & 3, nblk, tid);
+                    for (int ui = vcu; ui < NB * NKV * 64 + NKV; ui += G) {
+                        const bool mq = ui >= NB * NKV * 64; const int nblk = mq ? 64 : (ui & 63), bk = mq ? (ui - NB * NKV * 64) : (ui >> 6);
+                        att::unit(lds, qkv, ob, TB, sinks + (size_t)j * NH, bk >> 2, bk & 3, nblk, threadIdx.x);
                     }
                 } else {
-                    pg8::Gemm g{ob, (const bf16_t*)(wl + W_O), D, D, D, 0}; pg8::StaticOrder So; So.init(65, 4, G, bx);
-                    pg8::EpiResid E{li == 0 ? x : dout, hmeta, dout, hmeta, HB, ssq, bo + (size_t)j * D, nullptr};
-                    pg8::gemm_phase<pg8::EpiResid>(lds, g, So, E, tid);
+                    { IDS(); pg8::Gemm g{ob, (const bf16_t*)(wl + W_O), D, D, D, 0}; pg8::StaticOrder So; So.init(64, 4, G, bx);
+                      pg8::EpiResid E{HB, r_hb, nullptr, r_ssq, bo + (size_t)j * D, nullptr, r_mask};
+                      pg8::gemm_phase<pg8::EpiResid>(lds, g, So, E, tid); }
+                    if (!dry) { IDS(); for (int task = mw; task < 64; task += NGW) meta::task_res(task, ob, D, 0, (const bf16_t*)(wl + W_O), D, D, bo + (size_t)j * D, nullptr, hmeta, HB, ssqm, lane); }
                 }
             } else if (li == 1) {
                 bf16_t* GBb = (bf16_t*)(big + BIG_GB); bf16_t* Zb = (bf16_t*)(big + BIG_Z); bf16_t* Gb = (bf16_t*)(big + BIG_G);
                 if (ph == first) {
-                    pg8::Gemm g{HB, (const bf16_t*)(wts + W_CIN), D, D, D, 0}; pg8::StaticOrder So; So.init(65, 12, G, bx);
-                    pg8::EpiConvIn E{GBb, Zb, ssq};
-                    pg8::gemm_phase<pg8::EpiConvIn>(lds, g, So, E, tid);
+                    { IDS(); pg8::Gemm g{HB, (const bf16_t*)(wts + W_CIN), D, D, D, 0}; pg8::StaticOrder So; So.init(64, 12, G, bx);
+                      pg8::EpiConvIn E{GBb, Zb, ssq};
+                      pg8::gemm_phase<pg8::EpiConvIn>(lds, g, So, E, tid); }
+                    { IDS(); for (int task = mw; task < 128; task += NGW) meta::task_cin(task, HB, (const bf16_t*)(wts + W_CIN), ssqm, GBb, Zb, lane); }
                 } else if (ph == first + 1) {
+                    IDS();
                     for (int it = gtid; it < MT * 128; it += NGT) {
                         const int r = it >> 7, c8 = (it & 127) * 8;
                         int r1, r2;
-                        if (r < MR) { const int s = r & (S - 1), b = r >> 13; r1 = s >= 1 ? r - 1 : MR + b * NMETA + 15; r2 = s >= 2 ? r - 2 : MR + b * NMETA + 14 + s; }
+                        if (r < MR) { const int s = r & (S - 1); r1 = s >= 1 ? r - 1 : MR + 15; r2 = s >= 2 ? r - 2 : MR + 14 + s; }
                         else { const int m = (r - MR) & 15; r1 = m >= 1 ? r - 1 : -1; r2 = m >= 2 ? r - 2 : -1; }
                         const u32x4 z0 = *(const u32x4*)(Zb + (size_t)r * D + c8);
                         u32x4 z1 = (u32x4){0u, 0u, 0u, 0u}, z2 = (u32x4){0u, 0u, 0u, 0u};
@@ -627,31 +742,38 @@
                         *(u32x4*)(Gb + (size_t)r * D + c8) = ov;
                     }
                 } else {
-                    pg8::Gemm g{Gb, (const bf16_t*)(wts + W_COUT), D, D, D, 0}; pg8::StaticOrder So; So.init(65, 4, G, bx);
-                    pg8::EpiResid E{dout, hmeta, dout, hmeta, HB, ssq, nullptr, nullptr};
-                    pg8::gemm_phase<pg8::EpiResid>(lds, g, So, E, tid);
+                    { IDS(); pg8::Gemm g{Gb, (const bf16_t*)(wts + W_COUT), D, D, D, 0}; pg8::StaticOrder So; So.init(64, 4, G, bx);
+                      pg8::EpiResid E{HB, r_hb, nullptr, r_ssq, nullptr, nullptr, r_mask};
+                      pg8::gemm_phase<pg8::EpiResid>(lds, g, So, E, tid); }
+                    if (!dry) { IDS(); for (int task = mw; task < 64; task += NGW) meta::task_res(task, Gb, D, 0, (const bf16_t*)(wts + W_COUT), D, D, nullptr, nullptr, hmeta, HB, ssqm, lane); }
                 }
             } else {
                 bf16_t* MIX = (bf16_t*)big;
                 if (ph == first) {
+                    IDS();
                     LAS float* rsl = (LAS float*)lds;
                     const float* gmix = norm_mix + (size_t)2 * D;
-                    for (int ui = vcu; ui < NB * 129; ui += G) {
-                        const int b = ui / 129, t0 = (ui % 129) * 64;
+                    for (int ui = vcu; ui < NB * 128 + 1; ui += G) {
+                        const bool mq = ui >= NB * 128; const int b = mq ? 0 : (ui >> 7), t0 = mq ? 0 : NMETA + (ui & 127) * 64;
                         __syncthreads();
                         if (tid < 79) { const int t = t0 - 15 + tid; float rs = 0.f;
-                            if (t >= 0 && t < LSEQ) { const int row = rowof(b, t); const f32x4* p = (const f32x4*)(ssq + (size_t)row * 16); const f32x4 a = p[0], bb = p[1], c = p[2], d = p[3];
-                                const float s = ((a[0] + a[1]) + (a[2] + a[3])) + ((bb[0] + bb[1]) + (bb[2] + bb[3])) + ((c[0] + c[1]) + (c[2] + c[3])) + ((d[0] + d[1]) + (d[2] + d[3]));
+                            if (t >= 0 && t < LSEQ) { const int row = rowof(b, t); float s = 0.f;
+                                if (row < MR) { const f32x4* p = (const f32x4*)(ssq + (size_t)row * 16);
+#pragma unroll
+                                    for (int k = 0; k < 4; ++k) { const f32x4 a = p[k]; s += (a[0] + a[1]) + (a[2] + a[3]); } }
+                                else { const f32x4* p = (const f32x4*)(ssqm + (size_t)(row - MR) * 64);
+#pragma unroll
+                                    for (int k = 0; k < 16; ++k) { const f32x4 a = p[k]; s += (a[0] + a[1]) + (a[2] + a[3]); } }
                                 rs = 1.0f / sqrtf(s * (1.0f / D) + EPS); }
                             rsl[tid] = rs; }
                         __syncthreads();
                         const int c = 2 * tid, win = 2 << (c >> 8);
                         const f32x2 gg = *(const f32x2*)(gmix + c);
-#define POOL_A(t) ({ const int _t = (t); f32x2 _a = (f32x2){0.f, 0.f}; if (_t >= 0) { const int _row = rowof(b, _t); const float* _hp = _row < MR ? dout + (size_t)_row * D : hmeta + (size_t)(_row - MR) * D; \
-                            const f32x2 _h = *(const f32x2*)(_hp + c); const float _rs = rsl[_t - (t0 - 15)]; _a = _h * _rs * gg; } _a; })
+#define POOL_A(t) ({ const int _t = (t); f32x2 _a = (f32x2){0.f, 0.f}; if (_t >= 0) { const int _row = rowof(b, _t); const unsigned _hb = *(const unsigned*)(HB + (size_t)_row * D + c); \
+                            const f32x2 _h = (f32x2){__builtin_bit_cast(float, _hb << 16), __builtin_bit_cast(float, _hb & 0xffff0000u)}; const float _rs = rsl[_t - (t0 - 15)]; _a = _h * _rs * gg; } _a; })
                         f32x2 Ssum = (f32x2){0.f, 0.f};
                         for (int jj = 1; jj < win; ++jj) Ssum += POOL_A(t0 - jj);
-                        const int tend = t0 + 64 < LSEQ ? t0 + 64 : LSEQ;
+                        const int tend = mq ? NMETA : t0 + 64;
                         for (int t = t0; t < tend; ++t) {
                             const f32x2 at = POOL_A(t); Ssum += at;
                             const int cnt = win < t + 1 ? win : t + 1; const float ic = 1.0f / (float)cnt;
@@ -663,14 +785,18 @@
                     }
                     __syncthreads();
                 } else {
-                    pg8::Gemm g{MIX, (const bf16_t*)(wts + W_POOL), D, 256, 256, 256}; pg8::StaticOrder So; So.init(65, 4, G, bx);
-                    pg8::EpiResid E{dout, hmeta, dout, hmeta, HB, ssq, nullptr, pool_scale};
-                    pg8::gemm_phase<pg8::EpiResid>(lds, g, So, E, tid);
+                    { IDS(); pg8::Gemm g{MIX, (const bf16_t*)(wts + W_POOL), D, 256, 256, 256}; pg8::StaticOrder So; So.init(64, 4, G, bx);
+                      pg8::EpiResid E{HB, r_hb, nullptr, r_ssq, nullptr, pool_scale, r_mask};
+                      pg8::gemm_phase<pg8::EpiResid>(lds, g, So, E, tid); }
+                    if (!dry) { IDS(); for (int task = mw; task < 64; task += NGW) meta::task_res(task, MIX, D, 256, (const bf16_t*)(wts + W_POOL), 256, 256, nullptr, pool_scale, hmeta, HB, ssqm, lane); }
                 }
             }
         }
-        if (MK_N_LAUNCHES == 1 && ph + 1 < args.ph_hi) xcd_barrier(bar);
-    }
+        if (MK_N_LAUNCHES == 1 && dry) xcd_barrier(bar);
+        }
+        if (MK_N_LAUNCHES == 1 && ph + 1 < args.ph_hi) { xcd_barrier(bar); for (int xb = 0; xb < PROBE_XBAR; ++xb) xcd_barrier(bar); }
+    }
+#undef IDS
 }
 
 extern "C" void kernel_launch(void* const* d_in, const int* in_sizes, int n_in, void* d_out, int out_size, void* d_ws, size_t ws_size, hipStream_t stream) {
```

Result: faster. 2.067 ms (-12.6%).
